# Kernel tuning notes

Measured on AMD Instinct MI355X. Metric: run time of the kernel, lower is better.

## Reference

```python
"""Hybrid diffusion / flow-matching backbone trunk over latent tokens with an un-noised context prefix.

Layer 0 (even): [2-D axial-rotary GQA | bidirectional RWKV-7] as parallel head groups sharing one
input projection and one output projection. Layer 1 (odd): bidirectional Mamba-2 SSD.
Every layer is followed by a PEER product-key expert FFN. Each sub-layer is pre-RMSNorm + adaLN
(shift, scale, gate from SiLU(c) for latent tokens, from SiLU(c_ctx) for context tokens).
Context tokens use the same weights and read only context; latent tokens read context + latent.

Inputs:  x (BATCH, SEQ, D_MODEL), c (BATCH, D_MODEL), ctx (BATCH, CTX_LEN, D_MODEL), c_ctx (D_MODEL,),
         plus per-layer weights (stacked over layers of the same type).
Output:  latent stream (BATCH, SEQ, D_MODEL).
"""
import math
import jax
import jax.numpy as jnp
from jax import lax

D_MODEL = 1024
BATCH = 8
SEQ = 2048
DEPTH = 2

GRID_W = 64
CTX_LEN = 256
N_EVEN = (DEPTH + 1) // 2
N_ODD = DEPTH // 2
N_MOD = 6
EPS = 1e-6
F32 = jnp.float32

A_HEADS = 8
A_KV_HEADS = 2
A_GROUP = A_HEADS // A_KV_HEADS
A_HEAD_DIM = 64
A_Q = A_HEADS * A_HEAD_DIM
A_KV = A_KV_HEADS * A_HEAD_DIM
A_IN = A_Q + 2 * A_KV
A_BLOCK = 128
ROPE_THETA = 10000.0

B_HEADS = 8
B_HEAD_DIM = 64
B_WIDTH = B_HEADS * B_HEAD_DIM
B_DECAY_LORA = 64
B_AAA_LORA = 64
B_GATE_LORA = 128
B_IN = 3 * B_WIDTH + B_DECAY_LORA + B_AAA_LORA + B_GATE_LORA
B_GN_EPS = 64e-5

EVEN_IN = A_IN + B_IN
EVEN_MIX = A_Q + B_WIDTH

C_INNER = 2 * D_MODEL
C_HEAD_DIM = 64
C_HEADS = C_INNER // C_HEAD_DIM
C_GROUPS = 4
C_STATE = 128
C_CONV = 3
C_CHUNK = 128
C_CONV_DIM = C_INNER + 2 * C_GROUPS * C_STATE
ODD_IN = C_INNER + C_CONV_DIM + 2 * C_HEADS

P_HEADS = 8
P_KEYS = 128
P_EXPERTS = P_KEYS * P_KEYS
P_KEY_DIM = 128
P_TOPK = 16
P_BLOCK = 128


def _rmsnorm(x, gain):
    xf = x.astype(F32)
    y = xf * lax.rsqrt(jnp.mean(xf * xf, axis=-1, keepdims=True) + EPS)
    return (y * gain.astype(F32)).astype(x.dtype)


def _axial_angles(rows):
    t = jnp.arange(rows * GRID_W)
    row = (t // GRID_W).astype(F32)
    col = (t % GRID_W).astype(F32)
    m = A_HEAD_DIM // 4
    inv = ROPE_THETA ** (-jnp.arange(m, dtype=F32) / m)
    return row[:, None] * inv, col[:, None] * inv


def _rope_half(x, ang):
    m = x.shape[-1] // 2
    x1, x2 = x[..., :m], x[..., m:]
    cos, sin = jnp.cos(ang), jnp.sin(ang)
    return jnp.concatenate([x1 * cos - x2 * sin, x2 * cos + x1 * sin], axis=-1)


def _rope_2d(x, ang_r, ang_c):
    shape = (ang_r.shape[0],) + (1,) * (x.ndim - 3) + (ang_r.shape[1],)
    xf = x.astype(F32)
    half = A_HEAD_DIM // 2
    out = jnp.concatenate([_rope_half(xf[..., :half], ang_r.reshape(shape)),
                           _rope_half(xf[..., half:], ang_c.reshape(shape))], axis=-1)
    return out.astype(x.dtype)


def _attend(q, k, v):
    s = jnp.einsum('bqhgd,bkhd->bhgqk', q, k, preferred_element_type=F32) * (A_HEAD_DIM ** -0.5)
    p = jax.nn.softmax(s, axis=-1).astype(v.dtype)
    return jnp.einsum('bhgqk,bkhd->bqhgd', p, v)


def _gqa_mixer(zc, zl, q_gain, k_gain, ang_r, ang_c, with_ctx):
    bsz, lc, _ = zc.shape
    seq = zl.shape[1]

    def qkv(z):
        n = z.shape[1]
        q = _rmsnorm(z[..., :A_Q].reshape(bsz, n, A_KV_HEADS, A_GROUP, A_HEAD_DIM), q_gain)
        k = _rmsnorm(z[..., A_Q:A_Q + A_KV].reshape(bsz, n, A_KV_HEADS, A_HEAD_DIM), k_gain)
        v = z[..., A_Q + A_KV:].reshape(bsz, n, A_KV_HEADS, A_HEAD_DIM)
        return q, k, v

    qc, kc, vc = qkv(zc)
    ql, kl, vl = qkv(zl)
    ql = _rope_2d(ql, ang_r, ang_c)
    kl = _rope_2d(kl, ang_r, ang_c)
    k_all = jnp.concatenate([kc, kl], axis=1)
    v_all = jnp.concatenate([vc, vl], axis=1)
    nb = seq // A_BLOCK
    qb = jnp.moveaxis(ql.reshape(bsz, nb, A_BLOCK, A_KV_HEADS, A_GROUP, A_HEAD_DIM), 1, 0)
    ol = lax.map(lambda qblk: _attend(qblk, k_all, v_all), qb)
    ol = jnp.moveaxis(ol, 0, 1).reshape(bsz, seq, A_Q)
    oc = _attend(qc, kc, vc).reshape(bsz, lc, A_Q) if with_ctx else None
    return oc, ol


def _centred_shift(z):
    zp = jnp.pad(z, ((0, 0), (1, 1), (0, 0)))
    return 0.5 * (zp[:, :-2] + zp[:, 2:])


def _seg_reverse(t, lc):
    return jnp.concatenate([jnp.flip(t[:, :lc], axis=1), jnp.flip(t[:, lc:], axis=1)], axis=1)


def _wkv7_scan(r, w, k, v, kk, a):
    def step(s, inp):
        r_t, w_t, k_t, v_t, kk_t, a_t = inp
        sa = jnp.einsum('bhvk,bhk->bhv', s, -kk_t)
        s = (s * w_t[:, :, None, :] + sa[..., None] * (kk_t * a_t)[:, :, None, :]
             + v_t[..., None] * k_t[:, :, None, :])
        return s, jnp.einsum('bhvk,bhk->bhv', s, r_t)
    s0 = jnp.zeros(r.shape[1:] + (r.shape[-1],), F32)
    _, out = lax.scan(step, s0, (r, w, k, v, kk, a))
    return out


def _head_groupnorm(y, w, b):
    mu = jnp.mean(y, axis=-1, keepdims=True)
    var = jnp.mean(jnp.square(y - mu), axis=-1, keepdims=True)
    return (y - mu) * lax.rsqrt(var + B_GN_EPS) * w + b


def _rwkv7_mixer(zc, zl, mu, w0, w2, a0, a2, g2, k_k, k_a, r_k, gn_w, gn_b):
    bsz, lc, _ = zc.shape
    z = jnp.concatenate([zc + mu * (_centred_shift(zc) - zc),
                         zl + mu * (_centred_shift(zl) - zl)], axis=1)
    ln = z.shape[1]
    o1, o2, o3 = B_WIDTH, 2 * B_WIDTH, 3 * B_WIDTH
    o4 = o3 + B_DECAY_LORA
    o5 = o4 + B_AAA_LORA
    r, k, v = z[..., :o1], z[..., o1:o2], z[..., o2:o3]
    wl, al, gl = z[..., o3:o4], z[..., o4:o5], z[..., o5:]

    def heads(t):
        return t.reshape(bsz, ln, B_HEADS, B_HEAD_DIM).astype(F32)

    rh, vh = heads(r), heads(v)
    kk = heads(k * k_k)
    kk = kk / jnp.maximum(jnp.sqrt(jnp.sum(kk * kk, axis=-1, keepdims=True)), 1e-12)
    rk = r_k.reshape(B_HEADS, B_HEAD_DIM).astype(F32)
    gw = gn_w.reshape(B_HEADS, B_HEAD_DIM).astype(F32)
    gb = gn_b.reshape(B_HEADS, B_HEAD_DIM).astype(F32)
    g = jax.nn.sigmoid(gl) @ g2
    wt = jnp.tanh(wl)
    y = jnp.zeros((bsz, ln, B_HEADS, B_HEAD_DIM), F32)
    for d in range(2):
        w = -jax.nn.softplus(-(w0[d] + wt @ w2[d])) - 0.5
        decay = heads(jnp.exp(-jnp.exp(w.astype(F32))))
        a_lin = jax.nn.sigmoid(a0[d] + al @ a2[d])
        kd = k * (1 + (a_lin - 1) * k_a)
        ah, kdh = heads(a_lin), heads(kd)
        if d == 0:
            order = lambda t: t
        else:
            order = lambda t: _seg_reverse(t, lc)
        seqs = [jnp.moveaxis(order(t), 1, 0) for t in (rh, decay, kdh, vh, kk, ah)]
        out = order(jnp.moveaxis(_wkv7_scan(*seqs), 0, 1))
        bonus = jnp.sum(rh * kdh * rk, axis=-1, keepdims=True) * vh
        y = y + _head_groupnorm(out, gw, gb) + bonus
    y = y.reshape(bsz, ln, B_WIDTH).astype(zc.dtype) * g
    return y[:, :lc], y[:, lc:]


def _even_mixer(zc, zl, q_gain, k_gain, mu, w0, w2, a0, a2, g2, k_k, k_a, r_k, gn_w, gn_b,
                ang_r, ang_c, with_ctx):
    oc, ol = _gqa_mixer(zc[..., :A_IN], zl[..., :A_IN], q_gain, k_gain, ang_r, ang_c, with_ctx)
    rc, rl = _rwkv7_mixer(zc[..., A_IN:], zl[..., A_IN:], mu, w0, w2, a0, a2, g2,
                          k_k, k_a, r_k, gn_w, gn_b)
    yl = jnp.concatenate([ol, rl], axis=-1)
    yc = jnp.concatenate([oc, rc], axis=-1) if with_ctx else None
    return yc, yl


def _dwconv_centred(z, w, b):
    k, ch = w.shape
    y = lax.conv_general_dilated(z, w[:, None, :].astype(z.dtype), window_strides=(1,),
                                 padding=[(k // 2, k // 2)],
                                 dimension_numbers=('NWC', 'WIO', 'NWC'),
                                 feature_group_count=ch)
    return y + b.astype(z.dtype)


def _ssd_chunked(x, dt, a, bm, cm):
    bsz, ln, nh, hp = x.shape
    ng, ns = bm.shape[2], bm.shape[3]
    nr = nh // ng
    q = C_CHUNK
    nc = ln // q
    xd = (x.astype(F32) * dt[..., None]).reshape(bsz, nc, q, ng, nr, hp)
    cum = jnp.cumsum((dt * a).reshape(bsz, nc, q, ng, nr), axis=2)
    bc = bm.astype(F32).reshape(bsz, nc, q, ng, ns)
    cc = cm.astype(F32).reshape(bsz, nc, q, ng, ns)
    lower = jnp.tril(jnp.ones((q, q), bool))[None, None, :, :, None, None]
    seg = cum[:, :, :, None] - cum[:, :, None, :]
    decay_ij = jnp.exp(jnp.where(lower, seg, -jnp.inf))
    cb = jnp.einsum('bcign,bcjgn->bcijg', cc, bc)
    y_diag = jnp.einsum('bcijgr,bcjgrp->bcigrp', cb[..., None] * decay_ij, xd)
    decay_end = jnp.exp(cum[:, :, -1:] - cum)
    states = jnp.einsum('bcjgn,bcjgr,bcjgrp->bcgrpn', bc, decay_end, xd)
    chunk_decay = jnp.exp(cum[:, :, -1])

    def step(s, inp):
        st, dec = inp
        return s * dec[..., None, None] + st, s

    s0 = jnp.zeros((bsz, ng, nr, hp, ns), F32)
    _, s_prev = lax.scan(step, s0, (jnp.moveaxis(states, 1, 0), jnp.moveaxis(chunk_decay, 1, 0)))
    s_prev = jnp.moveaxis(s_prev, 0, 1)
    y_off = jnp.einsum('bcign,bcgrpn,bcigr->bcigrp', cc, s_prev, jnp.exp(cum))
    return (y_diag + y_off).reshape(bsz, ln, nh, hp)


def _mamba2_mixer(zc, zl, conv_w, conv_b, dt_bias, a_log, d_skip, norm_w, with_ctx):
    bsz, lc, _ = zc.shape
    o1 = C_INNER
    o2 = C_INNER + C_CONV_DIM
    gn = C_GROUPS * C_STATE
    z_gate = jnp.concatenate([zc[..., :o1], zl[..., :o1]], axis=1)
    xbc = jnp.concatenate([jax.nn.silu(_dwconv_centred(zc[..., o1:o2], conv_w, conv_b)),
                           jax.nn.silu(_dwconv_centred(zl[..., o1:o2], conv_w, conv_b))], axis=1)
    dt_raw = jnp.concatenate([zc[..., o2:], zl[..., o2:]], axis=1).astype(F32)
    ln = xbc.shape[1]
    xs = xbc[..., :C_INNER].reshape(bsz, ln, C_HEADS, C_HEAD_DIM)
    bm = xbc[..., C_INNER:C_INNER + gn].reshape(bsz, ln, C_GROUPS, C_STATE)
    cm = xbc[..., C_INNER + gn:].reshape(bsz, ln, C_GROUPS, C_STATE)
    y = d_skip.astype(F32)[:, None] * xs.astype(F32)
    for d in range(2):
        dt = jax.nn.softplus(dt_raw[..., d * C_HEADS:(d + 1) * C_HEADS] + dt_bias[d].astype(F32))
        a = -jnp.exp(a_log[d].astype(F32))
        if d == 0:
            order = lambda t: t
        else:
            order = lambda t: _seg_reverse(t, lc)
        y = y + order(_ssd_chunked(order(xs), order(dt), a, order(bm), order(cm)))
    y = y.reshape(bsz, ln, C_INNER).astype(zc.dtype)
    if not with_ctx:
        y, z_gate = y[:, lc:], z_gate[:, lc:]
    n = y.shape[1]
    yg = (y * jax.nn.silu(z_gate)).reshape(bsz, n, C_GROUPS, C_INNER // C_GROUPS)
    yn = _rmsnorm(yg, norm_w.reshape(C_GROUPS, C_INNER // C_GROUPS)).reshape(bsz, n, C_INNER)
    if with_ctx:
        return yn[:, :lc], yn[:, lc:]
    return None, yn


def _peer(h, w_q, sub_keys, u_tab, v_tab):
    t_all, dm = h.shape

    def block(hb):
        n = hb.shape[0]
        q = (hb @ w_q).reshape(n, P_HEADS, 2, P_KEY_DIM)
        s = jnp.einsum('thpd,hpnd->thpn', q, sub_keys).astype(F32)
        sv, si = lax.top_k(s, P_TOPK)
        cand_s = (sv[:, :, 0, :, None] + sv[:, :, 1, None, :]).reshape(n, P_HEADS, P_TOPK * P_TOPK)
        cand_i = (si[:, :, 0, :, None] * P_KEYS + si[:, :, 1, None, :]).reshape(n, P_HEADS, P_TOPK * P_TOPK)
        best_s, pos = lax.top_k(cand_s, P_TOPK)
        idx = jnp.take_along_axis(cand_i, pos, axis=-1)
        gate = jax.nn.softmax(best_s, axis=-1)
        act = jax.nn.gelu(jnp.einsum('td,thkd->thk', hb, u_tab[idx]).astype(F32), approximate=False)
        coef = (gate * act).astype(hb.dtype)
        return jnp.einsum('thk,thkd->td', coef, v_tab[idx])

    out = lax.map(block, h.reshape(t_all // P_BLOCK, P_BLOCK, dm))
    return out.reshape(t_all, dm)


def setup_inputs(seed: int = 0) -> dict:
    key = jax.random.key(seed)
    ks = list(jax.random.split(key, 40))

    def nrm(shape, scale):
        return jax.random.normal(ks.pop(), shape, F32) * scale

    def unif(shape, lo, hi):
        return jax.random.uniform(ks.pop(), shape, F32, lo, hi)

    def gain(shape):
        return 1.0 + nrm(shape, 0.02)

    dt0 = jnp.exp(unif((N_ODD, 2, C_HEADS), math.log(1e-3), math.log(1e-1)))
    return {
        'x': nrm((BATCH, SEQ, D_MODEL), 1.0),
        'c': nrm((BATCH, D_MODEL), 1.0),
        'ctx': nrm((BATCH, CTX_LEN, D_MODEL), 1.0),
        'c_ctx': nrm((D_MODEL,), 1.0),
        'mod_w': nrm((DEPTH, D_MODEL, N_MOD * D_MODEL), 0.3 * D_MODEL ** -0.5),
        'mod_b': nrm((DEPTH, N_MOD * D_MODEL), 0.02),
        'norm1_g': gain((DEPTH, D_MODEL)),
        'norm2_g': gain((DEPTH, D_MODEL)),
        'ev_w_in': nrm((N_EVEN, D_MODEL, EVEN_IN), D_MODEL ** -0.5),
        'ev_w_out': nrm((N_EVEN, EVEN_MIX, D_MODEL), EVEN_MIX ** -0.5),
        'attn_q_gain': gain((N_EVEN, A_HEAD_DIM)),
        'attn_k_gain': gain((N_EVEN, A_HEAD_DIM)),
        'rw_mu': unif((N_EVEN, B_IN), 0.0, 1.0),
        'rw_w0': unif((N_EVEN, 2, B_WIDTH), -6.5, -1.0),
        'rw_w2': nrm((N_EVEN, 2, B_DECAY_LORA, B_WIDTH), 0.1),
        'rw_a0': nrm((N_EVEN, 2, B_WIDTH), 0.1),
        'rw_a2': nrm((N_EVEN, 2, B_AAA_LORA, B_WIDTH), 0.5 * B_AAA_LORA ** -0.5),
        'rw_g2': nrm((N_EVEN, B_GATE_LORA, B_WIDTH), B_GATE_LORA ** -0.5),
        'rw_k_k': 0.85 + nrm((N_EVEN, B_WIDTH), 0.02),
        'rw_k_a': gain((N_EVEN, B_WIDTH)),
        'rw_r_k': nrm((N_EVEN, B_WIDTH), 0.1),
        'rw_gn_w': gain((N_EVEN, B_WIDTH)),
        'rw_gn_b': nrm((N_EVEN, B_WIDTH), 0.02),
        'ssd_w_in': nrm((N_ODD, D_MODEL, ODD_IN), D_MODEL ** -0.5),
        'ssd_conv_w': nrm((N_ODD, C_CONV, C_CONV_DIM), C_CONV ** -0.5),
        'ssd_conv_b': nrm((N_ODD, C_CONV_DIM), 0.02),
        'ssd_dt_bias': dt0 + jnp.log(-jnp.expm1(-dt0)),
        'ssd_a_log': jnp.log(unif((N_ODD, 2, C_HEADS), 1.0, 16.0)),
        'ssd_d': gain((N_ODD, C_HEADS)),
        'ssd_norm_w': gain((N_ODD, C_INNER)),
        'ssd_w_out': nrm((N_ODD, C_INNER, D_MODEL), C_INNER ** -0.5),
        'peer_w_q': nrm((DEPTH, D_MODEL, P_HEADS * 2 * P_KEY_DIM), D_MODEL ** -0.5),
        'peer_keys': nrm((DEPTH, P_HEADS, 2, P_KEYS, P_KEY_DIM), P_KEY_DIM ** -0.5),
        'peer_u': nrm((DEPTH, P_EXPERTS, D_MODEL), D_MODEL ** -0.5),
        'peer_v': nrm((DEPTH, P_EXPERTS, D_MODEL), P_HEADS ** -0.5),
    }


def reference(x, c, ctx, c_ctx, mod_w, mod_b, norm1_g, norm2_g, ev_w_in, ev_w_out,
              attn_q_gain, attn_k_gain, rw_mu, rw_w0, rw_w2, rw_a0, rw_a2, rw_g2, rw_k_k,
              rw_k_a, rw_r_k, rw_gn_w, rw_gn_b, ssd_w_in, ssd_conv_w, ssd_conv_b, ssd_dt_bias,
              ssd_a_log, ssd_d, ssd_norm_w, ssd_w_out, peer_w_q, peer_keys, peer_u, peer_v):
    bsz, seq, dm = x.shape
    lc = ctx.shape[1]
    rows = seq // GRID_W
    ang_r, ang_c = _axial_angles(rows)
    xl, xc = x, ctx
    for i in range(DEPTH):
        last = i == DEPTH - 1
        j = i // 2
        ml = (jax.nn.silu(c) @ mod_w[i] + mod_b[i]).reshape(bsz, 1, N_MOD, dm)
        mc = (jax.nn.silu(c_ctx) @ mod_w[i] + mod_b[i]).reshape(1, 1, N_MOD, dm)
        hl = _rmsnorm(xl, norm1_g[i]) * (1 + ml[:, :, 1]) + ml[:, :, 0]
        hc = _rmsnorm(xc, norm1_g[i]) * (1 + mc[:, :, 1]) + mc[:, :, 0]
        if i % 2 == 0:
            yc, yl = _even_mixer(hc @ ev_w_in[j], hl @ ev_w_in[j], attn_q_gain[j], attn_k_gain[j],
                                 rw_mu[j], rw_w0[j], rw_w2[j], rw_a0[j], rw_a2[j], rw_g2[j],
                                 rw_k_k[j], rw_k_a[j], rw_r_k[j], rw_gn_w[j], rw_gn_b[j],
                                 ang_r, ang_c, not last)
            w_out = ev_w_out[j]
        else:
            yc, yl = _mamba2_mixer(hc @ ssd_w_in[j], hl @ ssd_w_in[j], ssd_conv_w[j], ssd_conv_b[j],
                                   ssd_dt_bias[j], ssd_a_log[j], ssd_d[j], ssd_norm_w[j], not last)
            w_out = ssd_w_out[j]
        xl = xl + ml[:, :, 2] * (yl @ w_out)
        hl2 = _rmsnorm(xl, norm2_g[i]) * (1 + ml[:, :, 4]) + ml[:, :, 3]
        if last:
            f = _peer(hl2.reshape(-1, dm), peer_w_q[i], peer_keys[i], peer_u[i], peer_v[i])
            xl = xl + ml[:, :, 5] * f.reshape(bsz, seq, dm)
        else:
            xc = xc + mc[:, :, 2] * (yc @ w_out)
            hc2 = _rmsnorm(xc, norm2_g[i]) * (1 + mc[:, :, 4]) + mc[:, :, 3]
            f = _peer(jnp.concatenate([hc2.reshape(-1, dm), hl2.reshape(-1, dm)], axis=0),
                      peer_w_q[i], peer_keys[i], peer_u[i], peer_v[i])
            n_ctx_tok = bsz * lc
            xc = xc + mc[:, :, 5] * f[:n_ctx_tok].reshape(bsz, lc, dm)
            xl = xl + ml[:, :, 5] * f[n_ctx_tok:].reshape(bsz, seq, dm)
    return xl
```

## Files before the change

### kernel.hip

```cpp
#include <hip/hip_runtime.h>
#include <hip/hip_cooperative_groups.h>
#include <stdint.h>
#include <string.h>
#include <stdio.h>
namespace cg = cooperative_groups;

#define DI __device__ __forceinline__
typedef unsigned short bf16_t;
typedef short bf16x8 __attribute__((ext_vector_type(8)));
typedef float f32x16 __attribute__((ext_vector_type(16)));

constexpr int NB = 8, SEQ = 2048, LC = 256, LT = 2304, NTOK = 18432, DM = 1024;
constexpr int NTHR = 512;

constexpr size_t OFF_UB = 0;
constexpr size_t OFF_VB = OFF_UB + 33554432;
constexpr size_t OFF_WIN0 = OFF_VB + 33554432;
constexpr size_t OFF_WOUT0 = OFF_WIN0 + 5242880;
constexpr size_t OFF_WIN1 = OFF_WOUT0 + 3145728;
constexpr size_t OFF_WOUT1 = OFF_WIN1 + 10747904;
constexpr size_t OFF_WQ = OFF_WOUT1 + 4194304;
constexpr size_t OFF_KEYS = OFF_WQ + 8388608;
constexpr size_t OFF_W2C = OFF_KEYS + 1048576;
constexpr size_t OFF_A2C = OFF_W2C + 131072;
constexpr size_t OFF_G2T = OFF_A2C + 131072;
constexpr size_t OFF_MOD = OFF_G2T + 131072;
constexpr size_t OFF_X = OFF_MOD + 442368;
constexpr size_t OFF_H = OFF_X + 75497472;
constexpr size_t OFF_BIG = OFF_H + 37748736;
constexpr size_t B_Z0 = 0;
constexpr size_t B_DEC = 0;
constexpr size_t B_G = 75497472;
constexpr size_t B_QN = 94371840;
constexpr size_t B_KN = B_QN + 18874368;
constexpr size_t B_VT = B_KN + 4718592;
constexpr size_t B_R = B_VT + 4718592;
constexpr size_t B_KB = B_R + 18874368;
constexpr size_t B_KK = B_KB + 18874368;
constexpr size_t B_V = B_KK + 18874368;
constexpr size_t B_AL = B_V + 18874368;
constexpr size_t B_AW = B_AL + 37748736;
constexpr size_t B_AA = B_AW + 2359296;
constexpr size_t B_AG = B_AA + 2359296;
constexpr size_t B_YMIX = B_AG + 4718592;
constexpr size_t B_L0END = B_YMIX + 56623104;
constexpr size_t B_QP = 0;
constexpr size_t B_S = 75497472;
constexpr size_t B_EI = B_S + 150994944;
constexpr size_t B_EG = B_EI + 9437184;
constexpr size_t B_PEND = B_EG + 9437184;
constexpr size_t B_ZG = 0;
constexpr size_t B_ZX = 75497472;
constexpr size_t B_Y = B_ZX;
constexpr size_t B_DT = B_ZX + 113246208;
constexpr size_t B_XBC = B_DT + 4718592;
constexpr size_t B_YN = B_XBC;
constexpr size_t B_L1END = B_XBC + 113246208;
constexpr size_t BIG_SZ = B_L1END > B_L0END ? (B_L1END > B_PEND ? B_L1END : B_PEND) : (B_L0END > B_PEND ? B_L0END : B_PEND);
constexpr size_t WS_NEED = OFF_BIG + BIG_SZ;
static_assert(WS_NEED <= 536870912, "workspace too large");

constexpr int SMEM_BYTES = 157696;

struct P {
  const float *x, *c, *ctx, *c_ctx, *mod_w, *mod_b, *n1g, *n2g, *ev_w_in, *ev_w_out, *qg, *kg, *mu, *w0, *w2, *a0, *a2, *g2,
      *k_k, *k_a, *r_k, *gn_w, *gn_b, *ssd_w_in, *conv_w, *conv_b, *dt_bias, *a_log, *ssd_d, *ssd_nw, *ssd_w_out, *pwq, *pkeys,
      *pu, *pv;
  float* out;
  char* ws;
};

DI bf16_t f2bf(float f) {
  unsigned u = __float_as_uint(f);
  u += 0x7fffu + ((u >> 16) & 1u);
  return (bf16_t)(u >> 16);
}
DI float bf2f(bf16_t b) { return __uint_as_float(((unsigned)b) << 16); }
DI unsigned pack2(float a, float b) { return (unsigned)f2bf(a) | ((unsigned)f2bf(b) << 16); }
DI float lo2f(unsigned u) { return __uint_as_float(u << 16); }
DI float hi2f(unsigned u) { return __uint_as_float(u & 0xffff0000u); }
DI void unpack8(const uint4& r, float* v) {
  v[0] = lo2f(r.x); v[1] = hi2f(r.x); v[2] = lo2f(r.y); v[3] = hi2f(r.y);
  v[4] = lo2f(r.z); v[5] = hi2f(r.z); v[6] = lo2f(r.w); v[7] = hi2f(r.w);
}
DI uint4 pack8(const float* v) {
  uint4 r; r.x = pack2(v[0], v[1]); r.y = pack2(v[2], v[3]); r.z = pack2(v[4], v[5]); r.w = pack2(v[6], v[7]);
  return r;
}
DI float shx_(float v, int off, int lane) {
  return __builtin_bit_cast(float, __builtin_amdgcn_ds_bpermute((lane ^ off) << 2, __builtin_bit_cast(int, v)));
}
DI float shup_(float v, int off, int lane) {
  return __builtin_bit_cast(float, __builtin_amdgcn_ds_bpermute((lane - off) << 2, __builtin_bit_cast(int, v)));
}
#define SHX(v, o) shx_((v), (o), lane)
DI float wave_sum_(float v, int lane) {
#pragma unroll
  for (int o = 32; o > 0; o >>= 1) v += shx_(v, o, lane);
  return v;
}
#define wave_sum(v) wave_sum_((v), lane)
DI float dpp_f(float v, const int ctrl_sel) {
  int x = __builtin_bit_cast(int, v);
  int y;
  if (ctrl_sel == 0) y = __builtin_amdgcn_mov_dpp(x, 0xB1, 0xF, 0xF, true);
  else if (ctrl_sel == 1) y = __builtin_amdgcn_mov_dpp(x, 0x4E, 0xF, 0xF, true);
  else y = __builtin_amdgcn_mov_dpp(x, 0x141, 0xF, 0xF, true);
  return __builtin_bit_cast(float, y);
}
DI float reduce8(float v) {
  v += dpp_f(v, 0);
  v += dpp_f(v, 1);
  v += dpp_f(v, 2);
  return v;
}
DI float wave_sum_dpp(float v, int lane) {
  v += dpp_f(v, 0);
  v += dpp_f(v, 1);
  v += dpp_f(v, 2);
  v += __builtin_bit_cast(float, __builtin_amdgcn_mov_dpp(__builtin_bit_cast(int, v), 0x140, 0xF, 0xF, true));
  v += shx_(v, 16, lane);
  v += shx_(v, 32, lane);
  return v;
}
typedef float f32x2 __attribute__((ext_vector_type(2)));
DI void cvt16_fp8(const uint4& w, float* f) {
  f32x2 t;
  t = __builtin_amdgcn_cvt_pk_f32_fp8((int)w.x, false); f[0] = t.x; f[1] = t.y;
  t = __builtin_amdgcn_cvt_pk_f32_fp8((int)w.x, true); f[2] = t.x; f[3] = t.y;
  t = __builtin_amdgcn_cvt_pk_f32_fp8((int)w.y, false); f[4] = t.x; f[5] = t.y;
  t = __builtin_amdgcn_cvt_pk_f32_fp8((int)w.y, true); f[6] = t.x; f[7] = t.y;
  t = __builtin_amdgcn_cvt_pk_f32_fp8((int)w.z, false); f[8] = t.x; f[9] = t.y;
  t = __builtin_amdgcn_cvt_pk_f32_fp8((int)w.z, true); f[10] = t.x; f[11] = t.y;
  t = __builtin_amdgcn_cvt_pk_f32_fp8((int)w.w, false); f[12] = t.x; f[13] = t.y;
  t = __builtin_amdgcn_cvt_pk_f32_fp8((int)w.w, true); f[14] = t.x; f[15] = t.y;
}
DI float sigmoidf_(float x) { return 1.f / (1.f + __expf(-x)); }
DI float siluf_(float x) { return x / (1.f + __expf(-x)); }
DI float softplusf_(float y) { return fmaxf(y, 0.f) + log1pf(__expf(-fabsf(y))); }
DI int scanpos(int d, int pp) { return d ? (pp < LC ? LC - 1 - pp : LT + LC - 1 - pp) : pp; }
DI int rowmod(int n) { int b = n / LT; int pos = n - b * LT; return pos < LC ? 8 : b; }
DI const float* xin_row(const P& p, int n) {
  int b = n / LT, pos = n - b * LT;
  return pos < LC ? p.ctx + ((size_t)(b * LC + pos)) * DM : p.x + ((size_t)(b * SEQ + pos - LC)) * DM;
}

template <class Epi>
DI void gemm_tile(const int TIDX, const bf16_t* __restrict__ A, int lda, const bf16_t* __restrict__ Bt, int ldb, int K, int m0, int n0,
                  Epi epi, char* smem) {
  bf16_t* As = (bf16_t*)smem;
  bf16_t* Bs = As + 2 * 256 * 72;
  const int tid = TIDX, lane = tid & 63, wave = tid >> 6;
  const int wm = wave >> 1, wn = wave & 1;
  const int r = lane & 31, h8 = lane >> 5;
  f32x16 acc[2][2];
#pragma unroll
  for (int i = 0; i < 2; i++)
#pragma unroll
    for (int j = 0; j < 2; j++)
#pragma unroll
      for (int q = 0; q < 16; q++) acc[i][j][q] = 0.f;
  const int lrow = tid >> 3, lch = tid & 7;
  const bf16_t* Ap = A + (size_t)(m0 + lrow) * lda + lch * 8;
  const bf16_t* Bp = Bt + (size_t)(n0 + lrow) * ldb + lch * 8;
  const size_t sa = (size_t)64 * lda, sb_ = (size_t)64 * ldb;
  uint4 ra0 = *(const uint4*)(Ap), ra1 = *(const uint4*)(Ap + sa), ra2 = *(const uint4*)(Ap + 2 * sa), ra3 = *(const uint4*)(Ap + 3 * sa);
  uint4 rb0 = *(const uint4*)(Bp), rb1 = *(const uint4*)(Bp + sb_);
  __syncthreads();
  {
    bf16_t* Aw = As + lrow * 72 + lch * 8;
    bf16_t* Bw = Bs + lrow * 72 + lch * 8;
    *(uint4*)(Aw) = ra0; *(uint4*)(Aw + 64 * 72) = ra1; *(uint4*)(Aw + 128 * 72) = ra2; *(uint4*)(Aw + 192 * 72) = ra3;
    *(uint4*)(Bw) = rb0; *(uint4*)(Bw + 64 * 72) = rb1;
  }
  __syncthreads();
  const int nk = K >> 6;
  for (int kt = 0; kt < nk; kt++) {
    const int cur = kt & 1;
    const bool more = kt + 1 < nk;
    if (more) {
      const bf16_t* Aq = Ap + (kt + 1) * 64;
      const bf16_t* Bq = Bp + (kt + 1) * 64;
      ra0 = *(const uint4*)(Aq); ra1 = *(const uint4*)(Aq + sa); ra2 = *(const uint4*)(Aq + 2 * sa); ra3 = *(const uint4*)(Aq + 3 * sa);
      rb0 = *(const uint4*)(Bq); rb1 = *(const uint4*)(Bq + sb_);
    }
    const bf16_t* Ac = As + cur * 256 * 72 + (wm * 64 + r) * 72 + h8 * 8;
    const bf16_t* Bc = Bs + cur * 128 * 72 + (wn * 64 + r) * 72 + h8 * 8;
#pragma unroll
    for (int ks = 0; ks < 4; ks++) {
      bf16x8 a0 = *(const bf16x8*)(Ac + ks * 16);
      bf16x8 a1 = *(const bf16x8*)(Ac + 32 * 72 + ks * 16);
      bf16x8 b0 = *(const bf16x8*)(Bc + ks * 16);
      bf16x8 b1 = *(const bf16x8*)(Bc + 32 * 72 + ks * 16);
      acc[0][0] = __builtin_amdgcn_mfma_f32_32x32x16_bf16(a0, b0, acc[0][0], 0, 0, 0);
      acc[0][1] = __builtin_amdgcn_mfma_f32_32x32x16_bf16(a0, b1, acc[0][1], 0, 0, 0);
      acc[1][0] = __builtin_amdgcn_mfma_f32_32x32x16_bf16(a1, b0, acc[1][0], 0, 0, 0);
      acc[1][1] = __builtin_amdgcn_mfma_f32_32x32x16_bf16(a1, b1, acc[1][1], 0, 0, 0);
    }
    if (more) {
      const int nx = cur ^ 1;
      bf16_t* Aw = As + nx * 256 * 72 + lrow * 72 + lch * 8;
      bf16_t* Bw = Bs + nx * 128 * 72 + lrow * 72 + lch * 8;
      *(uint4*)(Aw) = ra0; *(uint4*)(Aw + 64 * 72) = ra1; *(uint4*)(Aw + 128 * 72) = ra2; *(uint4*)(Aw + 192 * 72) = ra3;
      *(uint4*)(Bw) = rb0; *(uint4*)(Bw + 64 * 72) = rb1;
    }
    __syncthreads();
  }
#pragma unroll
  for (int mt = 0; mt < 2; mt++)
#pragma unroll
    for (int nt = 0; nt < 2; nt++)
#pragma unroll
      for (int q = 0; q < 16; q++) {
        int m = m0 + wm * 64 + mt * 32 + (q & 3) + 8 * (q >> 2) + 4 * h8;
        int n = n0 + wn * 64 + nt * 32 + r;
        epi(m, n, acc[mt][nt][q]);
      }
}

DI void tconv(const int TIDX, const float* __restrict__ src, int lds_, int K, int N, bf16_t* __restrict__ dst, int ldd, int koff, int bid,
              int nb, char* smem) {
  float* t = (float*)smem;
  const int tn = N >> 6, tk = K >> 6;
  for (int tile = bid; tile < tk * tn; tile += nb) {
    const int k0 = (tile / tn) * 64, n0 = (tile % tn) * 64;
    __syncthreads();
    for (int e = TIDX; e < 4096; e += NTHR) {
      int kk = e >> 6, nn = e & 63;
      t[kk * 65 + nn] = src[(size_t)(k0 + kk) * lds_ + n0 + nn];
    }
    __syncthreads();
    for (int e = TIDX; e < 4096; e += NTHR) {
      int nn = e >> 6, kk = e & 63;
      dst[(size_t)(n0 + nn) * ldd + koff + k0 + kk] = f2bf(t[kk * 65 + nn]);
    }
  }
}
DI void conv_flat(const int TIDX, const float* __restrict__ src, bf16_t* __restrict__ dst, size_t count, int bid, int nb) {
  const size_t n4 = count >> 2;
  for (size_t i = (size_t)bid * NTHR + TIDX; i < n4; i += (size_t)nb * NTHR) {
    float4 v = ((const float4*)src)[i];
    uint2 o; o.x = pack2(v.x, v.y); o.y = pack2(v.z, v.w);
    ((uint2*)dst)[i] = o;
  }
}
DI void conv_fp8(const int TIDX, const float* __restrict__ src, unsigned char* __restrict__ dst, float* __restrict__ scl, int bid, int nb) {
  const int lane = TIDX & 63, wave = TIDX >> 6;
  for (int row = bid * 8 + wave; row < 16384; row += nb * 8) {
    const float* sp = src + (size_t)row * 1024 + lane * 16;
    float4 v0 = *(const float4*)(sp), v1 = *(const float4*)(sp + 4), v2 = *(const float4*)(sp + 8), v3 = *(const float4*)(sp + 12);
    float am = fmaxf(fmaxf(fmaxf(fabsf(v0.x), fabsf(v0.y)), fmaxf(fabsf(v0.z), fabsf(v0.w))),
                     fmaxf(fmaxf(fabsf(v1.x), fabsf(v1.y)), fmaxf(fabsf(v1.z), fabsf(v1.w))));
    am = fmaxf(am, fmaxf(fmaxf(fmaxf(fabsf(v2.x), fabsf(v2.y)), fmaxf(fabsf(v2.z), fabsf(v2.w))),
                         fmaxf(fmaxf(fabsf(v3.x), fabsf(v3.y)), fmaxf(fabsf(v3.z), fabsf(v3.w)))));
#pragma unroll
    for (int o = 32; o > 0; o >>= 1) am = fmaxf(am, shx_(am, o, lane));
    const float sc = am > 0.f ? 224.f / am : 1.f;
    if (lane == 0) scl[row] = am > 0.f ? am * (1.f / 224.f) : 1.f;
    uint4 o;
    int t = 0;
    t = __builtin_amdgcn_cvt_pk_fp8_f32(v0.x * sc, v0.y * sc, t, false); t = __builtin_amdgcn_cvt_pk_fp8_f32(v0.z * sc, v0.w * sc, t, true); o.x = (unsigned)t;
    t = __builtin_amdgcn_cvt_pk_fp8_f32(v1.x * sc, v1.y * sc, t, false); t = __builtin_amdgcn_cvt_pk_fp8_f32(v1.z * sc, v1.w * sc, t, true); o.y = (unsigned)t;
    t = __builtin_amdgcn_cvt_pk_fp8_f32(v2.x * sc, v2.y * sc, t, false); t = __builtin_amdgcn_cvt_pk_fp8_f32(v2.z * sc, v2.w * sc, t, true); o.z = (unsigned)t;
    t = __builtin_amdgcn_cvt_pk_fp8_f32(v3.x * sc, v3.y * sc, t, false); t = __builtin_amdgcn_cvt_pk_fp8_f32(v3.z * sc, v3.w * sc, t, true); o.w = (unsigned)t;
    *(uint4*)(dst + (size_t)row * 1024 + lane * 16) = o;
  }
}
DI void mod_gemv(const int TIDX, const P& p, int bid, int nb, char* smem) {
  float* sc = (float*)smem;
  float* red = sc + 9 * 1024;
  float* modo = (float*)(p.ws + OFF_MOD);
  for (int task = bid; task < 192; task += nb) {
    const int l = task / 96, j0 = (task % 96) * 64;
    __syncthreads();
    for (int e = TIDX; e < 9 * 1024; e += NTHR) {
      int rr = e >> 10, k = e & 1023;
      float v = rr < 8 ? p.c[rr * 1024 + k] : p.c_ctx[k];
      sc[e] = v / (1.f + expf(-v));
    }
    __syncthreads();
    const int kg = TIDX >> 6, col = TIDX & 63;
    float acc[9];
#pragma unroll
    for (int q = 0; q < 9; q++) acc[q] = 0.f;
    const float* W = p.mod_w + (size_t)l * 1024 * 6144 + j0 + col;
#pragma unroll 4
    for (int k = kg * 128; k < kg * 128 + 128; ++k) {
      float w = W[(size_t)k * 6144];
#pragma unroll
      for (int q = 0; q < 9; q++) acc[q] += sc[q * 1024 + k] * w;
    }
#pragma unroll
    for (int q = 0; q < 9; q++) red[(kg * 9 + q) * 64 + col] = acc[q];
    __syncthreads();
    for (int e = TIDX; e < 9 * 64; e += NTHR) {
      int rr = e >> 6, cc = e & 63;
      float s = p.mod_b[l * 6144 + j0 + cc];
#pragma unroll
      for (int g = 0; g < 8; g++) s += red[(g * 9 + rr) * 64 + cc];
      modo[(size_t)(l * 9 + rr) * 6144 + j0 + cc] = s;
    }
  }
}

DI void norm_rows(const int TIDX, const P& p, int layer, int which, bool from_input, bool latent_only, int bid, int nb) {
  const int lane = TIDX & 63, wave = TIDX >> 6;
  const float* mod = (const float*)(p.ws + OFF_MOD);
  const float* X = (const float*)(p.ws + OFF_X);
  bf16_t* H = (bf16_t*)(p.ws + OFF_H);
  const float* g = (which ? p.n2g : p.n1g) + layer * 1024;
  for (int n = bid * 8 + wave; n < NTOK; n += nb * 8) {
    int b = n / LT, pos = n - b * LT;
    if (latent_only && pos < LC) continue;
    const float* src = from_input ? xin_row(p, n) : X + (size_t)n * DM;
    float4 v[4];
    float ss = 0.f;
#pragma unroll
    for (int i = 0; i < 4; i++) {
      v[i] = *(const float4*)(src + i * 256 + lane * 4);
      ss += v[i].x * v[i].x + v[i].y * v[i].y + v[i].z * v[i].z + v[i].w * v[i].w;
    }
    ss = wave_sum(ss);
    const float rs = rsqrtf(ss * (1.f / 1024.f) + 1e-6f);
    const int rr = pos < LC ? 8 : b;
    const float* msc = mod + (size_t)(layer * 9 + rr) * 6144 + (which ? 4 : 1) * 1024;
    const float* msh = mod + (size_t)(layer * 9 + rr) * 6144 + (which ? 3 : 0) * 1024;
#pragma unroll
    for (int i = 0; i < 4; i++) {
      int idx = i * 256 + lane * 4;
      float4 gg = *(const float4*)(g + idx), sc = *(const float4*)(msc + idx), sh = *(const float4*)(msh + idx);
      float y0 = v[i].x * rs * gg.x * (1.f + sc.x) + sh.x;
      float y1 = v[i].y * rs * gg.y * (1.f + sc.y) + sh.y;
      float y2 = v[i].z * rs * gg.z * (1.f + sc.z) + sh.z;
      float y3 = v[i].w * rs * gg.w * (1.f + sc.w) + sh.w;
      uint2 o; o.x = pack2(y0, y1); o.y = pack2(y2, y3);
      *(uint2*)(H + (size_t)n * DM + idx) = o;
    }
  }
}

DI void rope8(float* v, int e, int t, int lane) {
  const int half = e >> 2, isx2 = (e >> 1) & 1, ibase = (e & 1) * 8;
  const float posf = half ? (float)(t & 63) : (float)(t >> 6);
#pragma unroll
  for (int j = 0; j < 8; j++) {
    float pv = SHX(v[j], 2);
    float inv = exp2f(-(float)(ibase + j) * 0.83048202f);
    float ang = posf * inv;
    float rev = ang * 0.15915494309f;
    rev -= floorf(rev);
    float sn = __builtin_amdgcn_sinf(rev), cs = __builtin_amdgcn_cosf(rev);
    v[j] = isx2 ? (v[j] * cs + pv * sn) : (v[j] * cs - pv * sn);
  }
}
DI void prep0(const int TIDX, const P& p, int bid, int nb) {
  char* big = p.ws + OFF_BIG;
  const bf16_t* Z = (const bf16_t*)(big + B_Z0);
  bf16_t* QN = (bf16_t*)(big + B_QN); bf16_t* KN = (bf16_t*)(big + B_KN); bf16_t* VT = (bf16_t*)(big + B_VT);
  bf16_t* R = (bf16_t*)(big + B_R); bf16_t* KB = (bf16_t*)(big + B_KB); bf16_t* KK = (bf16_t*)(big + B_KK);
  bf16_t* V = (bf16_t*)(big + B_V); bf16_t* AW = (bf16_t*)(big + B_AW); bf16_t* AA = (bf16_t*)(big + B_AA);
  bf16_t* AG = (bf16_t*)(big + B_AG);
  const int lane = TIDX & 63, wave = TIDX >> 6;
  for (int n = bid * 8 + wave; n < NTOK; n += nb * 8) {
    const int b = n / LT, pos = n - b * LT;
    const bool lat = pos >= LC;
    const int t = pos - LC;
    const bf16_t* zr = Z + (size_t)n * 2560;
    {
      const int head = lane >> 3, e = lane & 7;
      uint4 raw = *(const uint4*)(zr + head * 64 + e * 8);
      float v[8]; unpack8(raw, v);
      float ss = 0.f;
#pragma unroll
      for (int j = 0; j < 8; j++) ss += v[j] * v[j];
      ss += SHX(ss, 1); ss += SHX(ss, 2); ss += SHX(ss, 4);
      const float rs = rsqrtf(ss * (1.f / 64.f) + 1e-6f);
#pragma unroll
      for (int j = 0; j < 8; j++) v[j] = v[j] * rs * p.qg[e * 8 + j];
      if (lat) rope8(v, e, t, lane);
#pragma unroll
      for (int j = 0; j < 8; j++) v[j] *= 0.18033688011f;
      *(uint4*)(QN + ((size_t)(b * 8 + head) * LT + pos) * 64 + e * 8) = pack8(v);
    }
    {
      const int hh = (lane >> 3) & 3, e = lane & 7;
      uint4 raw = make_uint4(0, 0, 0, 0);
      if (lane < 32) raw = *(const uint4*)(zr + 512 + hh * 64 + e * 8);
      float v[8]; unpack8(raw, v);
      float kv[8];
      float ss = 0.f;
#pragma unroll
      for (int j = 0; j < 8; j++) ss += v[j] * v[j];
      ss += SHX(ss, 1); ss += SHX(ss, 2); ss += SHX(ss, 4);
      const float rs = rsqrtf(ss * (1.f / 64.f) + 1e-6f);
#pragma unroll
      for (int j = 0; j < 8; j++) kv[j] = v[j] * rs * p.kg[e * 8 + j];
      if (lat) rope8(kv, e, t, lane);
      if (lane < 16) {
        *(uint4*)(KN + ((size_t)(b * 2 + hh) * LT + pos) * 64 + e * 8) = pack8(kv);
      } else if (lane < 32) {
        const int kvh = hh - 2;
#pragma unroll
        for (int j = 0; j < 8; j++) VT[((size_t)(b * 2 + kvh) * 64 + e * 8 + j) * LT + pos] = f2bf(v[j]);
      }
    }
    const bool hasp = (pos != 0 && pos != LC), hasn = (pos != LC - 1 && pos != LT - 1);
    const bf16_t* zc = zr + 768;
#pragma unroll
    for (int i = 0; i < 7; i++) {
      const int j = i * 256 + lane * 4;
      uint2 cu = *(const uint2*)(zc + j);
      uint2 pu = make_uint2(0, 0), nu = make_uint2(0, 0);
      if (hasp) pu = *(const uint2*)(zc - 2560 + j);
      if (hasn) nu = *(const uint2*)(zc + 2560 + j);
      float4 m4 = *(const float4*)(p.mu + j);
      float cv[4] = {lo2f(cu.x), hi2f(cu.x), lo2f(cu.y), hi2f(cu.y)};
      float pv[4] = {lo2f(pu.x), hi2f(pu.x), lo2f(pu.y), hi2f(pu.y)};
      float nv[4] = {lo2f(nu.x), hi2f(nu.x), lo2f(nu.y), hi2f(nu.y)};
      float mm[4] = {m4.x, m4.y, m4.z, m4.w};
      float zm[4];
#pragma unroll
      for (int q = 0; q < 4; q++) zm[q] = cv[q] + mm[q] * (0.5f * (pv[q] + nv[q]) - cv[q]);
      if (i < 6) {
        const int cc = (i & 1) * 256 + lane * 4;
        const int head = cc >> 6, within = cc & 63;
        const size_t oidx = ((size_t)(b * 8 + head) * LT + pos) * 64 + within;
        uint2 o; o.x = pack2(zm[0], zm[1]); o.y = pack2(zm[2], zm[3]);
        if (i < 2) {
          *(uint2*)(R + oidx) = o;
        } else if (i < 4) {
          *(uint2*)(KB + oidx) = o;
          float4 kk4 = *(const float4*)(p.k_k + cc);
          float k0 = zm[0] * kk4.x, k1 = zm[1] * kk4.y, k2 = zm[2] * kk4.z, k3 = zm[3] * kk4.w;
          float ss = k0 * k0 + k1 * k1 + k2 * k2 + k3 * k3;
          ss += SHX(ss, 1); ss += SHX(ss, 2); ss += SHX(ss, 4); ss += SHX(ss, 8);
          const float inv = 1.f / fmaxf(sqrtf(ss), 1e-12f);
          uint2 o2; o2.x = pack2(k0 * inv, k1 * inv); o2.y = pack2(k2 * inv, k3 * inv);
          *(uint2*)(KK + oidx) = o2;
        } else {
          *(uint2*)(V + oidx) = o;
        }
      } else {
        if (lane < 16) {
          uint2 o; o.x = pack2(tanhf(zm[0]), tanhf(zm[1])); o.y = pack2(tanhf(zm[2]), tanhf(zm[3]));
          *(uint2*)(AW + (size_t)n * 64 + lane * 4) = o;
        } else if (lane < 32) {
          uint2 o; o.x = pack2(zm[0], zm[1]); o.y = pack2(zm[2], zm[3]);
          *(uint2*)(AA + (size_t)n * 64 + (lane - 16) * 4) = o;
        } else {
          uint2 o; o.x = pack2(sigmoidf_(zm[0]), sigmoidf_(zm[1])); o.y = pack2(sigmoidf_(zm[2]), sigmoidf_(zm[3]));
          *(uint2*)(AG + (size_t)n * 128 + (lane - 32) * 4) = o;
        }
      }
    }
  }
}

DI void wkv_task(const int TIDX, const P& p, int task, char* smem) {
  char* big = p.ws + OFF_BIG;
  const int d = task & 1, h = (task >> 1) & 7, b = task >> 4;
  const bf16_t* R = (const bf16_t*)(big + B_R); const bf16_t* KB = (const bf16_t*)(big + B_KB);
  const bf16_t* KK = (const bf16_t*)(big + B_KK); const bf16_t* V = (const bf16_t*)(big + B_V);
  const bf16_t* AL = (const bf16_t*)(big + B_AL) + (size_t)d * NB * 8 * LT * 64;
  const float* DEC = (const float*)(big + B_DEC) + (size_t)d * NB * 8 * LT * 64;
  const bf16_t* G = (const bf16_t*)(big + B_G);
  bf16_t* YM = (bf16_t*)(big + B_YMIX);
  float* bufs = (float*)smem;
  float* outb = bufs + 2 * 6 * 1024;
  const int tid = TIDX, lane = tid & 63;
  const int row = tid >> 3, ks = tid & 7;
  const int ls = tid >> 5, li = (tid & 31) * 2;
  const size_t hb = (size_t)(b * 8 + h) * LT;
  const float ka0 = p.k_a[h * 64 + li], ka1 = p.k_a[h * 64 + li + 1];
  float S[8];
#pragma unroll
  for (int j = 0; j < 8; j++) S[j] = 0.f;
  float pr[12];
  auto gload = [&](int chunk) {
    const int pos = scanpos(d, chunk * 16 + ls);
    const size_t e0 = (hb + pos) * 64 + li;
    unsigned r2 = *(const unsigned*)(R + e0), k2 = *(const unsigned*)(KB + e0), kk2 = *(const unsigned*)(KK + e0);
    unsigned v2 = *(const unsigned*)(V + e0), a2 = *(const unsigned*)(AL + e0);
    float2 dc = *(const float2*)(DEC + e0);
    float a_0 = lo2f(a2), a_1 = hi2f(a2);
    pr[0] = lo2f(r2); pr[1] = hi2f(r2);
    pr[2] = dc.x; pr[3] = dc.y;
    pr[4] = lo2f(k2) * (1.f + (a_0 - 1.f) * ka0); pr[5] = hi2f(k2) * (1.f + (a_1 - 1.f) * ka1);
    pr[6] = lo2f(v2); pr[7] = hi2f(v2);
    pr[8] = -lo2f(kk2); pr[9] = -hi2f(kk2);
    pr[10] = lo2f(kk2) * a_0; pr[11] = hi2f(kk2) * a_1;
  };
  auto lstore = [&](int bufi) {
    float* bb = bufs + bufi * 6 * 1024 + ls * 64 + li;
#pragma unroll
    for (int q = 0; q < 6; q++) *(float2*)(bb + q * 1024) = make_float2(pr[2 * q], pr[2 * q + 1]);
  };
  __syncthreads();
  gload(0);
  lstore(0);
  __syncthreads();
  const int nch = LT / 16;
  for (int ch = 0; ch < nch; ch++) {
    const int cur = ch & 1;
    if (ch + 1 < nch) gload(ch + 1);
    const float* bb = bufs + cur * 6 * 1024;
#pragma unroll 4
    for (int s = 0; s < 16; s++) {
      const float* q0 = bb + s * 64 + ks * 8;
      float4 kn0 = *(const float4*)(q0 + 4 * 1024), kn1 = *(const float4*)(q0 + 4 * 1024 + 4);
      float sa = S[0] * kn0.x + S[1] * kn0.y + S[2] * kn0.z + S[3] * kn0.w + S[4] * kn1.x + S[5] * kn1.y + S[6] * kn1.z +
                 S[7] * kn1.w;
      sa = reduce8(sa);
      const float vv = bb[3 * 1024 + s * 64 + row];
      float4 dc0 = *(const float4*)(q0 + 1 * 1024), dc1 = *(const float4*)(q0 + 1 * 1024 + 4);
      float4 bb0 = *(const float4*)(q0 + 5 * 1024), bb1 = *(const float4*)(q0 + 5 * 1024 + 4);
      float4 kd0 = *(const float4*)(q0 + 2 * 1024), kd1 = *(const float4*)(q0 + 2 * 1024 + 4);
      S[0] = S[0] * dc0.x + sa * bb0.x + vv * kd0.x;
      S[1] = S[1] * dc0.y + sa * bb0.y + vv * kd0.y;
      S[2] = S[2] * dc0.z + sa * bb0.z + vv * kd0.z;
      S[3] = S[3] * dc0.w + sa * bb0.w + vv * kd0.w;
      S[4] = S[4] * dc1.x + sa * bb1.x + vv * kd1.x;
      S[5] = S[5] * dc1.y + sa * bb1.y + vv * kd1.y;
      S[6] = S[6] * dc1.z + sa * bb1.z + vv * kd1.z;
      S[7] = S[7] * dc1.w + sa * bb1.w + vv * kd1.w;
      float4 r0 = *(const float4*)(q0), r1 = *(const float4*)(q0 + 4);
      float o = S[0] * r0.x + S[1] * r0.y + S[2] * r0.z + S[3] * r0.w + S[4] * r1.x + S[5] * r1.y + S[6] * r1.z + S[7] * r1.w;
      o = reduce8(o);
      if (ks == 0) outb[s * 64 + row] = o;
    }
    __syncthreads();
    {
      const int pos = scanpos(d, ch * 16 + ls);
      const int n = b * LT + pos;
      const float o0 = outb[ls * 64 + li], o1 = outb[ls * 64 + li + 1];
      float sm = o0 + o1;
#pragma unroll
      for (int off = 1; off < 32; off <<= 1) sm += SHX(sm, off);
      const float mean = sm * (1.f / 64.f);
      const float d0 = o0 - mean, d1 = o1 - mean;
      float vs = d0 * d0 + d1 * d1;
#pragma unroll
      for (int off = 1; off < 32; off <<= 1) vs += SHX(vs, off);
      const float rstd = rsqrtf(vs * (1.f / 64.f) + 64e-5f);
      const int c0 = h * 64 + li;
      float bs = bb[0 * 1024 + ls * 64 + li] * bb[2 * 1024 + ls * 64 + li] * p.r_k[c0] +
                 bb[0 * 1024 + ls * 64 + li + 1] * bb[2 * 1024 + ls * 64 + li + 1] * p.r_k[c0 + 1];
#pragma unroll
      for (int off = 1; off < 32; off <<= 1) bs += SHX(bs, off);
      const float v0 = bb[3 * 1024 + ls * 64 + li], v1 = bb[3 * 1024 + ls * 64 + li + 1];
      const unsigned g2 = *(const unsigned*)(G + (size_t)n * 512 + c0);
      const float y0 = (d0 * rstd * p.gn_w[c0] + p.gn_b[c0] + bs * v0) * lo2f(g2);
      const float y1 = (d1 * rstd * p.gn_w[c0 + 1] + p.gn_b[c0 + 1] + bs * v1) * hi2f(g2);
      *(unsigned*)(YM + (size_t)n * 1536 + 512 + d * 512 + c0) = pack2(y0, y1);
    }
    if (ch + 1 < nch) lstore(cur ^ 1);
    __syncthreads();
  }
}

DI void attn_task(const int TIDX, const P& p, int task, char* smem) {
  char* big = p.ws + OFF_BIG;
  int b, head, qt;
  if (task < 512) { qt = 1 + (task & 7); head = (task >> 3) & 7; b = task >> 6; }
  else { int t2 = task - 512; qt = 0; head = t2 & 7; b = t2 >> 3; }
  const int kvh = head >> 2;
  const int nkt = (qt == 0 ? 256 : LT) / 64;
  bf16_t* Ks = (bf16_t*)smem;
  bf16_t* Vs = Ks + 2 * 64 * 72;
  const bf16_t* Kg = (const bf16_t*)(big + B_KN) + (size_t)(b * 2 + kvh) * LT * 64;
  const bf16_t* Vg = (const bf16_t*)(big + B_VT) + (size_t)(b * 2 + kvh) * 64 * LT;
  const bf16_t* QN = (const bf16_t*)(big + B_QN);
  bf16_t* YM = (bf16_t*)(big + B_YMIX);
  const int tid = TIDX, lane = tid & 63, wave = tid >> 6;
  const int r = lane & 31, h8 = lane >> 5;
  const int q0 = qt * 256 + wave * 32;
  bf16x8 qf[4];
#pragma unroll
  for (int kk = 0; kk < 4; kk++)
    qf[kk] = *(const bf16x8*)(QN + ((size_t)(b * 8 + head) * LT + q0 + r) * 64 + kk * 16 + h8 * 8);
  f32x16 o0, o1;
#pragma unroll
  for (int q = 0; q < 16; q++) { o0[q] = 0.f; o1[q] = 0.f; }
  float m = -1e30f, l = 0.f;
  const int lr = tid >> 3, lc = tid & 7;
  uint4 kreg = *(const uint4*)(Kg + (size_t)lr * 64 + lc * 8);
  uint4 vreg = *(const uint4*)(Vg + (size_t)lr * LT + lc * 8);
  __syncthreads();
  *(uint4*)(Ks + lr * 72 + lc * 8) = kreg;
  *(uint4*)(Vs + lr * 72 + lc * 8) = vreg;
  __syncthreads();
  for (int kt = 0; kt < nkt; kt++) {
    const int cur = kt & 1;
    if (kt + 1 < nkt) {
      kreg = *(const uint4*)(Kg + (size_t)((kt + 1) * 64 + lr) * 64 + lc * 8);
      vreg = *(const uint4*)(Vg + (size_t)lr * LT + (kt + 1) * 64 + lc * 8);
    }
    const bf16_t* Kc = Ks + cur * 64 * 72;
    const bf16_t* Vc = Vs + cur * 64 * 72;
    f32x16 s0, s1;
#pragma unroll
    for (int q = 0; q < 16; q++) { s0[q] = 0.f; s1[q] = 0.f; }
#pragma unroll
    for (int kk = 0; kk < 4; kk++) {
      bf16x8 a0 = *(const bf16x8*)(Kc + r * 72 + kk * 16 + h8 * 8);
      bf16x8 a1 = *(const bf16x8*)(Kc + (32 + r) * 72 + kk * 16 + h8 * 8);
      s0 = __builtin_amdgcn_mfma_f32_32x32x16_bf16(a0, qf[kk], s0, 0, 0, 0);
      s1 = __builtin_amdgcn_mfma_f32_32x32x16_bf16(a1, qf[kk], s1, 0, 0, 0);
    }
    float mx = s0[0];
#pragma unroll
    for (int q = 1; q < 16; q++) mx = fmaxf(mx, s0[q]);
#pragma unroll
    for (int q = 0; q < 16; q++) mx = fmaxf(mx, s1[q]);
    mx = fmaxf(mx, SHX(mx, 32));
    const float mnew = fmaxf(m, mx);
    const float alpha = exp2f(m - mnew);
    float sum = 0.f;
#pragma unroll
    for (int q = 0; q < 16; q++) { s0[q] = exp2f(s0[q] - mnew); sum += s0[q]; }
#pragma unroll
    for (int q = 0; q < 16; q++) { s1[q] = exp2f(s1[q] - mnew); sum += s1[q]; }
    l = l * alpha + sum;
    m = mnew;
#pragma unroll
    for (int q = 0; q < 16; q++) { o0[q] *= alpha; o1[q] *= alpha; }
#pragma unroll
    for (int t = 0; t < 2; t++) {
#pragma unroll
      for (int s = 0; s < 2; s++) {
        union { bf16x8 v; unsigned u[4]; } pf;
#pragma unroll
        for (int q = 0; q < 4; q++) {
          float x0 = t ? s1[8 * s + 2 * q] : s0[8 * s + 2 * q];
          float x1 = t ? s1[8 * s + 2 * q + 1] : s0[8 * s + 2 * q + 1];
          pf.u[q] = pack2(x0, x1);
        }
        const int kb = 32 * t + 16 * s + 4 * h8;
        union { bf16x8 v; uint2 u[2]; } v0, v1;
        v0.u[0] = *(const uint2*)(Vc + r * 72 + kb);
        v0.u[1] = *(const uint2*)(Vc + r * 72 + kb + 8);
        v1.u[0] = *(const uint2*)(Vc + (32 + r) * 72 + kb);
        v1.u[1] = *(const uint2*)(Vc + (32 + r) * 72 + kb + 8);
        o0 = __builtin_amdgcn_mfma_f32_32x32x16_bf16(v0.v, pf.v, o0, 0, 0, 0);
        o1 = __builtin_amdgcn_mfma_f32_32x32x16_bf16(v1.v, pf.v, o1, 0, 0, 0);
      }
    }
    if (kt + 1 < nkt) {
      *(uint4*)(Ks + (cur ^ 1) * 64 * 72 + lr * 72 + lc * 8) = kreg;
      *(uint4*)(Vs + (cur ^ 1) * 64 * 72 + lr * 72 + lc * 8) = vreg;
    }
    __syncthreads();
  }
  l += SHX(l, 32);
  const float inv = 1.f / l;
  bf16_t* orow = YM + (size_t)(b * LT + q0 + r) * 1536 + head * 64;
#pragma unroll
  for (int g4 = 0; g4 < 4; g4++) {
    uint2 w0, w1;
    w0.x = pack2(o0[4 * g4] * inv, o0[4 * g4 + 1] * inv); w0.y = pack2(o0[4 * g4 + 2] * inv, o0[4 * g4 + 3] * inv);
    w1.x = pack2(o1[4 * g4] * inv, o1[4 * g4 + 1] * inv); w1.y = pack2(o1[4 * g4 + 2] * inv, o1[4 * g4 + 3] * inv);
    *(uint2*)(orow + 8 * g4 + 4 * h8) = w0;
    *(uint2*)(orow + 32 + 8 * g4 + 4 * h8) = w1;
  }
}

DI void route_task(const int TIDX, const P& p, int n0, char* smem) {
  char* big = p.ws + OFF_BIG;
  const float* S = (const float*)(big + B_S);
  int* EI = (int*)(big + B_EI);
  float* EG = (float*)(big + B_EG);
  float* sc = (float*)smem;
  float* sv = sc + 256 * 129;
  unsigned char* si = (unsigned char*)(sv + 256 * 16);
  const int tid = TIDX;
  __syncthreads();
  for (int e = tid; e < 256 * 128; e += NTHR) {
    int row = e >> 7, j = e & 127;
    sc[row * 129 + j] = S[(size_t)n0 * 2048 + e];
  }
  __syncthreads();
  if (tid < 256) {
    const float* rowp = sc + tid * 129;
    float pv = __builtin_inff();
    int pi = -1;
    for (int k = 0; k < 16; k++) {
      float bv = -__builtin_inff();
      int bi = 0;
      for (int j = 0; j < 128; j++) {
        float x = rowp[j];
        bool elig = (x < pv) || (x == pv && j > pi);
        if (elig && x > bv) { bv = x; bi = j; }
      }
      sv[tid * 16 + k] = bv;
      si[tid * 16 + k] = (unsigned char)bi;
      pv = bv; pi = bi;
    }
  }
  __syncthreads();
  if (tid < 128) {
    const int tl = tid >> 3, head = tid & 7;
    const int r0 = tl * 16 + head * 2, r1 = r0 + 1;
    const float* a = sv + r0 * 16;
    const float* bq = sv + r1 * 16;
    float* eg = sc + tid * 17;
    const int n = n0 + tl;
    float pv = __builtin_inff();
    int pc = -1;
    float mx = 0.f, sum = 0.f;
    for (int k = 0; k < 16; k++) {
      float bv = -__builtin_inff();
      int bc = 0;
      for (int i = 0; i < 16; i++) {
        const int jn = 16 / (i + 1);
        const float ai = a[i];
        for (int j = 0; j < jn; j++) {
          float x = ai + bq[j];
          int c = i * 16 + j;
          bool elig = (x < pv) || (x == pv && c > pc);
          if (elig && x > bv) { bv = x; bc = c; }
        }
      }
      if (k == 0) mx = bv;
      float ev = __expf(bv - mx);
      sum += ev;
      eg[k] = ev;
      EI[(size_t)n * 128 + head * 16 + k] = (int)si[r0 * 16 + (bc >> 4)] * 128 + (int)si[r1 * 16 + (bc & 15)];
      pv = bv; pc = bc;
    }
    const float inv = 1.f / sum;
    for (int k = 0; k < 16; k++) EG[(size_t)n * 128 + head * 16 + k] = eg[k] * inv;
  }
}


DI int f2ord(float f) { int s = __float_as_int(f); return s ^ ((s >> 31) & 0x7fffffff); }
DI float ord2f(int s) { return __int_as_float(s ^ ((s >> 31) & 0x7fffffff)); }
DI void ce_desc(int& a, int& b) { int hi = max(a, b), lo = min(a, b); a = hi; b = lo; }
template <int N>
DI void bsort_desc(int* v) {
#pragma unroll
  for (int k = 2; k <= N; k <<= 1)
#pragma unroll
    for (int j = k >> 1; j > 0; j >>= 1)
#pragma unroll
      for (int i = 0; i < N; i++) {
        const int l = i ^ j;
        if (l > i) {
          if ((i & k) == 0) ce_desc(v[i], v[l]); else ce_desc(v[l], v[i]);
        }
      }
}
DI void merge16(int* a, const int* b) {
#pragma unroll
  for (int i = 0; i < 16; i++) a[i] = max(a[i], b[15 - i]);
#pragma unroll
  for (int j = 8; j > 0; j >>= 1)
#pragma unroll
    for (int i = 0; i < 16; i++) {
      const int l = i ^ j;
      if (l > i) ce_desc(a[i], a[l]);
    }
}
DI void top16_of_64(int* v) {
  bsort_desc<16>(v); bsort_desc<16>(v + 16); bsort_desc<16>(v + 32); bsort_desc<16>(v + 48);
  merge16(v, v + 16); merge16(v + 32, v + 48); merge16(v, v + 32);
}
DI void route2_task(const int TIDX, const P& p, int layer, int m0, int head, char* smem) {
  char* big = p.ws + OFF_BIG;
  const bf16_t* QP = (const bf16_t*)(big + B_QP);
  int* EI = (int*)(big + B_EI);
  float* EG = (float*)(big + B_EG);
  bf16_t* Ks = (bf16_t*)smem;
  unsigned char* sidx = (unsigned char*)(Ks + 256 * 136);
  const bf16_t* keys = (const bf16_t*)(p.ws + OFF_KEYS) + (size_t)(layer * 16 + head * 2) * 128 * 128;
  const int tid = TIDX, lane = tid & 63, wave = tid >> 6;
  const int r = lane & 31, h8 = lane >> 5;
  __syncthreads();
  {
    const int row = tid >> 1, half = tid & 1;
#pragma unroll
    for (int q = 0; q < 8; q++)
      *(uint4*)(Ks + row * 136 + half * 64 + q * 8) = *(const uint4*)(keys + (size_t)row * 128 + half * 64 + q * 8);
  }
  __syncthreads();
  const int tok = m0 + wave * 32 + r;
  int la[16], lb[16];
#pragma unroll
  for (int pp = 0; pp < 2; pp++) {
    bf16x8 qf[8];
#pragma unroll
    for (int ks = 0; ks < 8; ks++)
      qf[ks] = *(const bf16x8*)(QP + (size_t)tok * 2048 + head * 256 + pp * 128 + ks * 16 + h8 * 8);
    int v[64];
#pragma unroll
    for (int kt = 0; kt < 4; kt++) {
      f32x16 acc;
#pragma unroll
      for (int q = 0; q < 16; q++) acc[q] = 0.f;
#pragma unroll
      for (int ks = 0; ks < 8; ks++) {
        bf16x8 a = *(const bf16x8*)(Ks + (pp * 128 + kt * 32 + r) * 136 + ks * 16 + h8 * 8);
        acc = __builtin_amdgcn_mfma_f32_32x32x16_bf16(a, qf[ks], acc, 0, 0, 0);
      }
#pragma unroll
      for (int q = 0; q < 16; q++) v[kt * 16 + q] = (f2ord(acc[q]) & ~127) | (kt * 32 + (q & 3) + 8 * (q >> 2) + 4 * h8);
    }
    top16_of_64(v);
    int pr[16];
#pragma unroll
    for (int i = 0; i < 16; i++) pr[i] = __builtin_amdgcn_ds_bpermute((lane ^ 32) << 2, v[i]);
    merge16(v, pr);
#pragma unroll
    for (int i = 0; i < 16; i++) { if (pp == 0) la[i] = v[i]; else lb[i] = v[i]; }
  }
  {
    unsigned* sw = (unsigned*)(sidx + tid * 32);
#pragma unroll
    for (int i = 0; i < 4; i++) {
      sw[i] = (la[4 * i] & 127) | ((la[4 * i + 1] & 127) << 8) | ((la[4 * i + 2] & 127) << 16) | ((la[4 * i + 3] & 127) << 24);
      sw[4 + i] = (lb[4 * i] & 127) | ((lb[4 * i + 1] & 127) << 8) | ((lb[4 * i + 2] & 127) << 16) | ((lb[4 * i + 3] & 127) << 24);
    }
  }
  float fa[16], fb[16];
#pragma unroll
  for (int i = 0; i < 16; i++) { fa[i] = ord2f(la[i]); fb[i] = ord2f(lb[i]); }
  int c[64];
  {
    int cnt = 0;
#pragma unroll
    for (int i = 0; i < 16; i++)
#pragma unroll
      for (int j = 0; j < 16; j++)
        if ((i + 1) * (j + 1) <= 16) { c[cnt] = (f2ord(fa[i] + fb[j]) & ~255) | (i * 16 + j); cnt++; }
#pragma unroll
    for (int q = 50; q < 64; q++) c[q] = (int)0x80000000;
  }
  top16_of_64(c);
  const float mx = ord2f(c[0]);
  float ev[16], sum = 0.f;
#pragma unroll
  for (int k = 0; k < 16; k++) { ev[k] = __expf(ord2f(c[k]) - mx); sum += ev[k]; }
  const float inv = 1.f / sum;
  const size_t ob = (size_t)tok * 128 + head * 16;
#pragma unroll
  for (int k = 0; k < 16; k++) {
    const int code = c[k] & 255;
    const int ia = sidx[tid * 32 + (code >> 4)], ib = sidx[tid * 32 + 16 + (code & 15)];
    if (h8 == 0) EI[ob + k] = ia * 128 + ib; else EG[ob + k] = ev[k] * inv;
  }
}

DI void peer_gather(const int TIDX, const P& p, int layer, bool last, int bid, int nb, const bool dry) {
  char* big = p.ws + OFF_BIG;
  const int* EI = (const int*)(big + B_EI);
  const float* EG = (const float*)(big + B_EG);
  const unsigned char* UB = (const unsigned char*)(p.ws + OFF_UB);
  const unsigned char* VB = (const unsigned char*)(p.ws + OFF_VB);
  const float* US = (const float*)(p.ws + OFF_UB + 16777216);
  const float* VS = (const float*)(p.ws + OFF_VB + 16777216);
  const bf16_t* H = (const bf16_t*)(p.ws + OFF_H);
  const float* X = (const float*)(p.ws + OFF_X);
  bf16_t* Hw = dry ? (bf16_t*)(big + B_QP) : (bf16_t*)(p.ws + OFF_H);
  float* Xw = dry ? (float*)(big + B_S) : (float*)(p.ws + OFF_X);
  const float* mod = (const float*)(p.ws + OFF_MOD);
  const int lane = TIDX & 63, wave = TIDX >> 6;
  for (int n = bid * 8 + wave; n < NTOK; n += nb * 8) {
    const int b = n / LT, pos = n - b * LT;
    if (last && pos < LC) continue;
    float hv[16];
    {
      uint4 h0 = *(const uint4*)(H + (size_t)n * DM + lane * 16);
      uint4 h1 = *(const uint4*)(H + (size_t)n * DM + lane * 16 + 8);
      unpack8(h0, hv); unpack8(h1, hv + 8);
    }
    const int id_lo = EI[(size_t)n * 128 + lane], id_hi = EI[(size_t)n * 128 + 64 + lane];
    const float g_lo = EG[(size_t)n * 128 + lane], g_hi = EG[(size_t)n * 128 + 64 + lane];
    const float us_lo = US[id_lo], us_hi = US[id_hi], vs_lo = VS[id_lo], vs_hi = VS[id_hi];
    float act_lo = 0.f, act_hi = 0.f;
#pragma unroll 1
    for (int half = 0; half < 2; half++) {
      const int idv = half ? id_hi : id_lo;
      float actv = 0.f;
#pragma unroll 8
      for (int e = 0; e < 64; e++) {
        const int id = __builtin_amdgcn_readlane(idv, e);
        const uint4 w = *(const uint4*)(UB + (size_t)id * 1024 + lane * 16);
        float uv[16];
        cvt16_fp8(w, uv);
        float d0 = 0.f, d1 = 0.f;
#pragma unroll
        for (int j = 0; j < 8; j++) { d0 += hv[j] * uv[j]; d1 += hv[8 + j] * uv[8 + j]; }
        const float dsum = wave_sum_dpp(d0 + d1, lane);
        if (lane == e) actv = dsum;
      }
      if (half) act_hi = actv; else act_lo = actv;
    }
    act_lo *= us_lo; act_hi *= us_hi;
    const float cf_lo = g_lo * 0.5f * act_lo * (1.f + erff(act_lo * 0.70710678f)) * vs_lo;
    const float cf_hi = g_hi * 0.5f * act_hi * (1.f + erff(act_hi * 0.70710678f)) * vs_hi;
    float acc[16];
#pragma unroll
    for (int j = 0; j < 16; j++) acc[j] = 0.f;
#pragma unroll 1
    for (int half = 0; half < 2; half++) {
      const int idv = half ? id_hi : id_lo;
      const float cfv = half ? cf_hi : cf_lo;
#pragma unroll 8
      for (int e = 0; e < 64; e++) {
        const int id = __builtin_amdgcn_readlane(idv, e);
        const float cf = __builtin_bit_cast(float, __builtin_amdgcn_readlane(__builtin_bit_cast(int, cfv), e));
        const uint4 w = *(const uint4*)(VB + (size_t)id * 1024 + lane * 16);
        float uv[16];
        cvt16_fp8(w, uv);
#pragma unroll
        for (int j = 0; j < 16; j++) acc[j] += cf * uv[j];
      }
    }
    const int rr = pos < LC ? 8 : b;
    const float* gate = mod + (size_t)(layer * 9 + rr) * 6144 + 5 * 1024 + lane * 16;
    const float* xr = X + (size_t)n * DM + lane * 16;
    float xo[16];
#pragma unroll
    for (int q = 0; q < 4; q++) {
      float4 x0 = *(const float4*)(xr + q * 4), g0 = *(const float4*)(gate + q * 4);
      xo[q * 4 + 0] = x0.x + g0.x * acc[q * 4 + 0]; xo[q * 4 + 1] = x0.y + g0.y * acc[q * 4 + 1];
      xo[q * 4 + 2] = x0.z + g0.z * acc[q * 4 + 2]; xo[q * 4 + 3] = x0.w + g0.w * acc[q * 4 + 3];
    }
    if (last) {
      float* orow = p.out + ((size_t)(b * SEQ + pos - LC)) * DM + lane * 16;
#pragma unroll
      for (int q = 0; q < 4; q++) *(float4*)(orow + q * 4) = make_float4(xo[q * 4], xo[q * 4 + 1], xo[q * 4 + 2], xo[q * 4 + 3]);
    } else {
      float ss = 0.f;
#pragma unroll
      for (int j = 0; j < 16; j++) ss += xo[j] * xo[j];
      ss = wave_sum(ss);
      const float rs = rsqrtf(ss * (1.f / 1024.f) + 1e-6f);
      const float* g = p.n1g + (layer + 1) * 1024 + lane * 16;
      const float* msc = mod + (size_t)((layer + 1) * 9 + rr) * 6144 + 1 * 1024 + lane * 16;
      const float* msh = mod + (size_t)((layer + 1) * 9 + rr) * 6144 + lane * 16;
      float* xw = Xw + (size_t)n * DM + lane * 16;
#pragma unroll
      for (int q = 0; q < 4; q++) *(float4*)(xw + q * 4) = make_float4(xo[q * 4], xo[q * 4 + 1], xo[q * 4 + 2], xo[q * 4 + 3]);
      float y[16];
#pragma unroll
      for (int j = 0; j < 16; j++) y[j] = xo[j] * rs * g[j] * (1.f + msc[j]) + msh[j];
      *(uint4*)(Hw + (size_t)n * DM + lane * 16) = pack8(y);
      *(uint4*)(Hw + (size_t)n * DM + lane * 16 + 8) = pack8(y + 8);
    }
  }
}

DI void conv_phase(const int TIDX, const P& p, int bid, int nb) {
  char* big = p.ws + OFF_BIG;
  const bf16_t* ZX = (const bf16_t*)(big + B_ZX);
  bf16_t* XBC = (bf16_t*)(big + B_XBC);
  const int total = NTOK * 384;
  for (int it = bid * NTHR + TIDX; it < total; it += nb * NTHR) {
    const int n = it / 384, c8 = (it - n * 384) * 8;
    const int b = n / LT, pos = n - b * LT;
    const bool hasp = (pos != 0 && pos != LC), hasn = (pos != LC - 1 && pos != LT - 1);
    const bf16_t* zc = ZX + (size_t)n * 3072 + c8;
    uint4 cu = *(const uint4*)zc, pu = make_uint4(0, 0, 0, 0), nu = make_uint4(0, 0, 0, 0);
    if (hasp) pu = *(const uint4*)(zc - 3072);
    if (hasn) nu = *(const uint4*)(zc + 3072);
    float cv[8], pv[8], nv[8], y[8];
    unpack8(cu, cv); unpack8(pu, pv); unpack8(nu, nv);
#pragma unroll
    for (int j = 0; j < 8; j++) {
      float a = p.conv_b[c8 + j] + p.conv_w[c8 + j] * pv[j] + p.conv_w[3072 + c8 + j] * cv[j] + p.conv_w[6144 + c8 + j] * nv[j];
      y[j] = siluf_(a);
    }
    *(uint4*)(XBC + (size_t)n * 3072 + c8) = pack8(y);
  }
}

DI void ssd_task(const int TIDX, const P& p, int task, char* smem) {
  char* big = p.ws + OFF_BIG;
  const int b = task >> 5, h = task & 31, g = h >> 3;
  bf16_t* Cs = (bf16_t*)smem;
  bf16_t* Bs = Cs + 128 * 136;
  bf16_t* BT = Bs + 128 * 136;
  bf16_t* xT = BT + 128 * 136;
  bf16_t* sb = xT + 64 * 136;
  float* cum = (float*)(sb + 64 * 136);
  float* dtv = cum + 128;
  const bf16_t* XBC = (const bf16_t*)(big + B_XBC);
  const float* DT = (const float*)(big + B_DT);
  bf16_t* Y = (bf16_t*)(big + B_Y);
  const int tid = TIDX, lane = tid & 63, wave = tid >> 6;
  const int r = lane & 31, h8 = lane >> 5;
  const float dskip = p.ssd_d[h];
  for (int d = 0; d < 2; d++) {
    const float a = -expf(p.a_log[d * 32 + h]);
    const float bias = p.dt_bias[d * 32 + h];
    f32x16 sacc;
#pragma unroll
    for (int q = 0; q < 16; q++) sacc[q] = 0.f;
    __syncthreads();
    for (int e = tid; e < 64 * 136; e += NTHR) sb[e] = 0;
    for (int c = 0; c < 18; c++) {
      __syncthreads();
      if (wave == 0) {
        const int i0 = lane * 2, i1 = i0 + 1;
        const int p0 = scanpos(d, c * 128 + i0), p1 = scanpos(d, c * 128 + i1);
        const float dt0 = softplusf_(DT[(size_t)(b * LT + p0) * 64 + d * 32 + h] + bias);
        const float dt1 = softplusf_(DT[(size_t)(b * LT + p1) * 64 + d * 32 + h] + bias);
        const float a0 = a * dt0, a1 = a0 + a * dt1;
        float tot = a1;
#pragma unroll
        for (int off = 1; off < 64; off <<= 1) {
          float t = shup_(tot, off, lane);
          if (lane >= off) tot += t;
        }
        const float excl = tot - a1;
        cum[i0] = excl + a0; cum[i1] = excl + a1;
        dtv[i0] = dt0; dtv[i1] = dt1;
      }
      __syncthreads();
      const float cl = cum[127];
      {
        const int j = tid >> 2, part = tid & 3;
        const int pos = scanpos(d, c * 128 + j);
        const bf16_t* rowp = XBC + (size_t)(b * LT + pos) * 3072;
        const float wj = __expf(cl - cum[j]) * dtv[j];
#pragma unroll
        for (int q = 0; q < 4; q++) {
          const int col = part * 32 + q * 8;
          uint4 cvv = *(const uint4*)(rowp + 2560 + g * 128 + col);
          *(uint4*)(Cs + j * 136 + col) = cvv;
          uint4 bvv = *(const uint4*)(rowp + 2048 + g * 128 + col);
          *(uint4*)(Bs + j * 136 + col) = bvv;
          float bf[8]; unpack8(bvv, bf);
#pragma unroll
          for (int e = 0; e < 8; e++) BT[(col + e) * 136 + j] = f2bf(bf[e] * wj);
        }
#pragma unroll
        for (int q = 0; q < 2; q++) {
          const int col = part * 16 + q * 8;
          uint4 xv = *(const uint4*)(rowp + h * 64 + col);
          const bf16_t* xe = (const bf16_t*)&xv;
#pragma unroll
          for (int e = 0; e < 8; e++) xT[(col + e) * 136 + j] = xe[e];
        }
      }
      __syncthreads();
      const int it = wave >> 1;
      f32x16 G0, G1;
#pragma unroll
      for (int q = 0; q < 16; q++) { G0[q] = 0.f; G1[q] = 0.f; }
      {
        const int jt0 = (wave & 1) * 2, jt1 = jt0 + 1;
        if (jt0 <= it) {
#pragma unroll
          for (int ks = 0; ks < 8; ks++) {
            bf16x8 av = *(const bf16x8*)(Cs + (it * 32 + r) * 136 + ks * 16 + h8 * 8);
            bf16x8 b0 = *(const bf16x8*)(Bs + (jt0 * 32 + r) * 136 + ks * 16 + h8 * 8);
            G0 = __builtin_amdgcn_mfma_f32_32x32x16_bf16(av, b0, G0, 0, 0, 0);
            if (jt1 <= it) {
              bf16x8 b1 = *(const bf16x8*)(Bs + (jt1 * 32 + r) * 136 + ks * 16 + h8 * 8);
              G1 = __builtin_amdgcn_mfma_f32_32x32x16_bf16(av, b1, G1, 0, 0, 0);
            }
          }
        }
      }
      __syncthreads();
      {
        bf16_t* Ms = Bs;
        const int jt0 = (wave & 1) * 2;
        const int j0 = jt0 * 32 + r, j1 = j0 + 32;
        const float cj0 = cum[j0], cj1 = cum[j1], dj0 = dtv[j0], dj1 = dtv[j1];
#pragma unroll
        for (int q = 0; q < 16; q++) {
          const int i = it * 32 + (q & 3) + 8 * (q >> 2) + 4 * h8;
          const float ci = cum[i];
          float m0 = (j0 <= i) ? G0[q] * __expf(ci - cj0) * dj0 : 0.f;
          float m1 = (j1 <= i) ? G1[q] * __expf(ci - cj1) * dj1 : 0.f;
          Ms[i * 136 + j0] = f2bf(m0);
          Ms[i * 136 + j1] = f2bf(m1);
        }
      }
      __syncthreads();
      {
        const bf16_t* Ms = Bs;
        const int pt = wave & 1;
        f32x16 yd, yo;
#pragma unroll
        for (int q = 0; q < 16; q++) { yd[q] = 0.f; yo[q] = 0.f; }
#pragma unroll
        for (int ks = 0; ks < 8; ks++) {
          if (ks < (it + 1) * 2) {
            bf16x8 av = *(const bf16x8*)(Ms + (it * 32 + r) * 136 + ks * 16 + h8 * 8);
            bf16x8 bv = *(const bf16x8*)(xT + (pt * 32 + r) * 136 + ks * 16 + h8 * 8);
            yd = __builtin_amdgcn_mfma_f32_32x32x16_bf16(av, bv, yd, 0, 0, 0);
          }
          bf16x8 cv = *(const bf16x8*)(Cs + (it * 32 + r) * 136 + ks * 16 + h8 * 8);
          bf16x8 sv = *(const bf16x8*)(sb + (pt * 32 + r) * 136 + ks * 16 + h8 * 8);
          yo = __builtin_amdgcn_mfma_f32_32x32x16_bf16(cv, sv, yo, 0, 0, 0);
        }
        if (c >= 2) {
          const int pp = pt * 32 + r;
#pragma unroll
          for (int q = 0; q < 16; q++) {
            const int i = it * 32 + (q & 3) + 8 * (q >> 2) + 4 * h8;
            float y = yd[q] + __expf(cum[i]) * yo[q];
            const int pos = scanpos(d, c * 128 + i);
            const size_t idx = (size_t)(b * LT + pos) * 2048 + h * 64 + pp;
            if (d == 0) y += dskip * bf2f(xT[pp * 136 + i]);
            else y += bf2f(Y[idx]);
            Y[idx] = f2bf(y);
          }
        }
      }
      __syncthreads();
      {
        const int pt = wave & 1, nt = wave >> 1;
        const float ecl = __expf(cl);
#pragma unroll
        for (int q = 0; q < 16; q++) sacc[q] *= ecl;
#pragma unroll
        for (int ks = 0; ks < 8; ks++) {
          bf16x8 av = *(const bf16x8*)(xT + (pt * 32 + r) * 136 + ks * 16 + h8 * 8);
          bf16x8 bv = *(const bf16x8*)(BT + (nt * 32 + r) * 136 + ks * 16 + h8 * 8);
          sacc = __builtin_amdgcn_mfma_f32_32x32x16_bf16(av, bv, sacc, 0, 0, 0);
        }
#pragma unroll
        for (int q = 0; q < 16; q++) {
          const int pp = pt * 32 + (q & 3) + 8 * (q >> 2) + 4 * h8;
          sb[pp * 136 + nt * 32 + r] = f2bf(sacc[q]);
        }
      }
    }
  }
}

DI void gate_norm(const int TIDX, const P& p, int bid, int nb) {
  char* big = p.ws + OFF_BIG;
  const bf16_t* Y = (const bf16_t*)(big + B_Y);
  const bf16_t* ZG = (const bf16_t*)(big + B_ZG);
  bf16_t* YN = (bf16_t*)(big + B_YN);
  const int lane = TIDX & 63, wave = TIDX >> 6;
  for (int n = bid * 8 + wave; n < NTOK; n += nb * 8) {
    const int b = n / LT, pos = n - b * LT;
    if (pos < LC) continue;
#pragma unroll
    for (int gq = 0; gq < 4; gq++) {
      const int base = gq * 512 + lane * 8;
      uint4 yv = *(const uint4*)(Y + (size_t)n * 2048 + base);
      uint4 zv = *(const uint4*)(ZG + (size_t)n * 2048 + base);
      float y[8], z[8];
      unpack8(yv, y); unpack8(zv, z);
      float ss = 0.f;
#pragma unroll
      for (int j = 0; j < 8; j++) { y[j] = y[j] * siluf_(z[j]); ss += y[j] * y[j]; }
      ss = wave_sum(ss);
      const float rs = rsqrtf(ss * (1.f / 512.f) + 1e-6f);
#pragma unroll
      for (int j = 0; j < 8; j++) y[j] = y[j] * rs * p.ssd_nw[base + j];
      *(uint4*)(YN + (size_t)n * 2048 + base) = pack8(y);
    }
  }
}

DI void run_phase(const int TIDX, const P& p, int ph, int bid, int nb, char* smem, const bool dry = false) {
  char* ws = p.ws;
  char* big = ws + OFF_BIG;
  float* X = (float*)(ws + OFF_X);
  const float* mod = (const float*)(ws + OFF_MOD);
  bf16_t* H = (bf16_t*)(ws + OFF_H);
  switch (ph) {
    case 0: {
      mod_gemv(TIDX, p, bid, nb, smem);
      tconv(TIDX, p.ev_w_in, 2560, 1024, 2560, (bf16_t*)(ws + OFF_WIN0), 1024, 0, bid, nb, smem);
      tconv(TIDX, p.ev_w_out, 1024, 1024, 1024, (bf16_t*)(ws + OFF_WOUT0), 1536, 0, bid, nb, smem);
      tconv(TIDX, p.ev_w_out + 512 * 1024, 1024, 512, 1024, (bf16_t*)(ws + OFF_WOUT0), 1536, 1024, bid, nb, smem);
      tconv(TIDX, p.ssd_w_in, 5184, 1024, 5184, (bf16_t*)(ws + OFF_WIN1), 1024, 0, bid, nb, smem);
      tconv(TIDX, p.ssd_w_out, 1024, 2048, 1024, (bf16_t*)(ws + OFF_WOUT1), 2048, 0, bid, nb, smem);
      tconv(TIDX, p.pwq, 2048, 1024, 2048, (bf16_t*)(ws + OFF_WQ), 1024, 0, bid, nb, smem);
      tconv(TIDX, p.pwq + 1024 * 2048, 2048, 1024, 2048, (bf16_t*)(ws + OFF_WQ) + 2048 * 1024, 1024, 0, bid, nb, smem);
      tconv(TIDX, p.w2, 512, 64, 512, (bf16_t*)(ws + OFF_W2C), 64, 0, bid, nb, smem);
      tconv(TIDX, p.w2 + 64 * 512, 512, 64, 512, (bf16_t*)(ws + OFF_W2C) + 512 * 64, 64, 0, bid, nb, smem);
      tconv(TIDX, p.a2, 512, 64, 512, (bf16_t*)(ws + OFF_A2C), 64, 0, bid, nb, smem);
      tconv(TIDX, p.a2 + 64 * 512, 512, 64, 512, (bf16_t*)(ws + OFF_A2C) + 512 * 64, 64, 0, bid, nb, smem);
      tconv(TIDX, p.g2, 512, 128, 512, (bf16_t*)(ws + OFF_G2T), 128, 0, bid, nb, smem);
      conv_flat(TIDX, p.pkeys, (bf16_t*)(ws + OFF_KEYS), (size_t)2 * 16 * 128 * 128, bid, nb);
      conv_fp8(TIDX, p.pu, (unsigned char*)(ws + OFF_UB), (float*)(ws + OFF_UB + 16777216), bid, nb);
      conv_fp8(TIDX, p.pv, (unsigned char*)(ws + OFF_VB), (float*)(ws + OFF_VB + 16777216), bid, nb);
    } break;
    case 1: norm_rows(TIDX, p, 0, 0, true, false, bid, nb); break;
    case 2: {
      bf16_t* Z = (bf16_t*)(big + B_Z0);
      auto epi = [=](int m, int n, float v) { Z[(size_t)m * 2560 + n] = f2bf(v); };
      for (int t = bid; t < 72 * 20; t += nb) {
        int mt = t / 20, nt = t % 20;
        gemm_tile(TIDX, H, 1024, (const bf16_t*)(ws + OFF_WIN0), 1024, 1024, mt * 256, nt * 128, epi, smem);
      }
    } break;
    case 3: prep0(TIDX, p, bid, nb); break;
    case 4: {
      float* DEC = (float*)(big + B_DEC);
      bf16_t* AL = (bf16_t*)(big + B_AL);
      bf16_t* G = (bf16_t*)(big + B_G);
      const float* w0 = p.w0; const float* a0 = p.a0;
      auto epi1 = [=](int m, int n, float v) {
        int d = n >> 9, c = n & 511, hh = c >> 6, i = c & 63;
        int b = m / LT, pos = m - b * LT;
        float x = w0[n] + v;
        float w = -softplusf_(-x) - 0.5f;
        DEC[(size_t)d * (NB * 8 * LT * 64) + ((size_t)(b * 8 + hh) * LT + pos) * 64 + i] = expf(-expf(w));
      };
      auto epi2 = [=](int m, int n, float v) {
        int d = n >> 9, c = n & 511, hh = c >> 6, i = c & 63;
        int b = m / LT, pos = m - b * LT;
        AL[(size_t)d * (NB * 8 * LT * 64) + ((size_t)(b * 8 + hh) * LT + pos) * 64 + i] = f2bf(sigmoidf_(a0[n] + v));
      };
      auto epi3 = [=](int m, int n, float v) { G[(size_t)m * 512 + n] = f2bf(v); };
      for (int t = bid; t < 1440; t += nb) {
        if (t < 576) {
          gemm_tile(TIDX, (const bf16_t*)(big + B_AW), 64, (const bf16_t*)(ws + OFF_W2C), 64, 64, (t >> 3) * 256, (t & 7) * 128, epi1, smem);
        } else if (t < 1152) {
          int t2 = t - 576;
          gemm_tile(TIDX, (const bf16_t*)(big + B_AA), 64, (const bf16_t*)(ws + OFF_A2C), 64, 64, (t2 >> 3) * 256, (t2 & 7) * 128, epi2, smem);
        } else {
          int t2 = t - 1152;
          gemm_tile(TIDX, (const bf16_t*)(big + B_AG), 128, (const bf16_t*)(ws + OFF_G2T), 128, 128, (t2 >> 2) * 256, (t2 & 3) * 128, epi3, smem);
        }
      }
    } break;
    case 5: {
      if (nb >= 256) {
        if (bid < 128) wkv_task(TIDX, p, bid, smem);
        else for (int t = bid - 128; t < 576; t += nb - 128) attn_task(TIDX, p, t, smem);
      } else {
        for (int t = bid; t < 128; t += nb) wkv_task(TIDX, p, t, smem);
        for (int t = bid; t < 576; t += nb) attn_task(TIDX, p, t, smem);
      }
    } break;
    case 6: {
      const float* gate = mod;
      const float* xc_ = p.ctx; const float* xl_ = p.x;
      auto epi = [=](int m, int n, float v) {
        int b = m / LT, pos = m - b * LT;
        int rr = pos < LC ? 8 : b;
        const float* xr = pos < LC ? xc_ + ((size_t)(b * LC + pos)) * DM : xl_ + ((size_t)(b * SEQ + pos - LC)) * DM;
        X[(size_t)m * DM + n] = xr[n] + gate[(size_t)rr * 6144 + 2 * 1024 + n] * v;
      };
      for (int t = bid; t < 72 * 8; t += nb)
        gemm_tile(TIDX, (const bf16_t*)(big + B_YMIX), 1536, (const bf16_t*)(ws + OFF_WOUT0), 1536, 1536, (t >> 3) * 256, (t & 7) * 128, epi, smem);
    } break;
    case 7: norm_rows(TIDX, p, 0, 1, false, false, bid, nb); break;
    case 8: {
      bf16_t* QP = (bf16_t*)(big + B_QP);
      auto epi = [=](int m, int n, float v) { QP[(size_t)m * 2048 + n] = f2bf(v); };
      for (int t = bid; t < 72 * 16; t += nb)
        gemm_tile(TIDX, H, 1024, (const bf16_t*)(ws + OFF_WQ), 1024, 1024, (t >> 4) * 256, (t & 15) * 128, epi, smem);
    } break;
    case 9: break;
    case 10:
      for (int t = bid; t < 72 * 8; t += nb) route2_task(TIDX, p, 0, (t >> 3) * 256, t & 7, smem);
      break;
    case 11: peer_gather(TIDX, p, 0, false, bid, nb, dry); break;
    case 12: {
      bf16_t* ZG = (bf16_t*)(big + B_ZG);
      bf16_t* ZX = (bf16_t*)(big + B_ZX);
      float* DT = (float*)(big + B_DT);
      auto epi = [=](int m, int n, float v) {
        if (n < 2048) ZG[(size_t)m * 2048 + n] = f2bf(v);
        else if (n < 5120) ZX[(size_t)m * 3072 + n - 2048] = f2bf(v);
        else if (n < 5184) DT[(size_t)m * 64 + n - 5120] = v;
      };
      for (int t = bid; t < 72 * 41; t += nb) {
        int mt = t / 41, nt = t % 41;
        gemm_tile(TIDX, H, 1024, (const bf16_t*)(ws + OFF_WIN1), 1024, 1024, mt * 256, nt * 128, epi, smem);
      }
    } break;
    case 13: {
      conv_phase(TIDX, p, bid, nb);
      conv_fp8(TIDX, p.pu + (size_t)16384 * 1024, (unsigned char*)(ws + OFF_UB), (float*)(ws + OFF_UB + 16777216), bid, nb);
      conv_fp8(TIDX, p.pv + (size_t)16384 * 1024, (unsigned char*)(ws + OFF_VB), (float*)(ws + OFF_VB + 16777216), bid, nb);
    } break;
    case 14:
      for (int t = bid; t < 256; t += nb) ssd_task(TIDX, p, t, smem);
      break;
    case 15: gate_norm(TIDX, p, bid, nb); break;
    case 16: {
      const float* gate = mod + (size_t)9 * 6144;
      auto epi = [=](int m, int n, float v) {
        int b = m / LT;
        X[(size_t)m * DM + n] += gate[(size_t)b * 6144 + 2 * 1024 + n] * v;
      };
      for (int t = bid; t < 64 * 8; t += nb) {
        int mtl = t >> 3, b = mtl >> 3, mt = b * 9 + 1 + (mtl & 7);
        gemm_tile(TIDX, (const bf16_t*)(big + B_YN), 2048, (const bf16_t*)(ws + OFF_WOUT1), 2048, 2048, mt * 256, (t & 7) * 128, epi, smem);
      }
    } break;
    case 17: norm_rows(TIDX, p, 1, 1, false, true, bid, nb); break;
    case 18: {
      bf16_t* QP = (bf16_t*)(big + B_QP);
      auto epi = [=](int m, int n, float v) { QP[(size_t)m * 2048 + n] = f2bf(v); };
      for (int t = bid; t < 64 * 16; t += nb) {
        int mtl = t >> 4, b = mtl >> 3, mt = b * 9 + 1 + (mtl & 7);
        gemm_tile(TIDX, H, 1024, (const bf16_t*)(ws + OFF_WQ) + 2048 * 1024, 1024, 1024, mt * 256, (t & 15) * 128, epi, smem);
      }
    } break;
    case 19: break;
    case 20:
      for (int t = bid; t < 64 * 8; t += nb) {
        int mtl = t >> 3, b = mtl >> 3, mt = b * 9 + 1 + (mtl & 7);
        route2_task(TIDX, p, 1, mt * 256, t & 7, smem);
      }
      break;
    case 21: peer_gather(TIDX, p, 1, true, bid, nb, false); break;
  }
}
constexpr int NPHASE = 22;
#ifndef DUP_MASK
#define DUP_MASK 0u
#endif

__global__ void __launch_bounds__(NTHR) mega(P p) {
  __shared__ __attribute__((aligned(16))) char smem[SMEM_BYTES];
  cg::grid_group grid = cg::this_grid();
#define PHC(i, last)                                             \
  {                                                              \
    P q = p;                                                     \
    int bid = blockIdx.x, nb = gridDim.x;                        \
    char* sm = smem;                                             \
    int TIDX = __builtin_amdgcn_workitem_id_x();                 \
    asm volatile("" : "+s"(q.ws), "+s"(bid), "+s"(nb), "+v"(TIDX)); \
    if ((DUP_MASK >> i) & 1) { run_phase(TIDX, q, i, bid, nb, sm, true); grid.sync(); } \
    run_phase(TIDX, q, i, bid, nb, sm);                          \
    if (!last) grid.sync();                                      \
  }
  PHC(0, 0) PHC(1, 0) PHC(2, 0) PHC(3, 0) PHC(4, 0) PHC(5, 0) PHC(6, 0) PHC(7, 0) PHC(8, 0) PHC(10, 0)
  PHC(11, 0) PHC(12, 0) PHC(13, 0) PHC(14, 0) PHC(15, 0) PHC(16, 0) PHC(17, 0) PHC(18, 0) PHC(20, 0) PHC(21, 1)
}

extern "C" void kernel_launch(void* const* d_in, const int* in_sizes, int n_in, void* d_out, int out_size, void* d_ws,
                              size_t ws_size, hipStream_t stream) {
  static int grid_blocks = 0;
  if (!grid_blocks) {
    int dev = 0, cus = 0, per_cu = 0;
    hipGetDevice(&dev);
    hipDeviceGetAttribute(&cus, hipDeviceAttributeMultiprocessorCount, dev);
    hipOccupancyMaxActiveBlocksPerMultiprocessor(&per_cu, mega, NTHR, 0);
    if (per_cu < 1) per_cu = 1;
    grid_blocks = cus * per_cu;
  }
  P p;
  memset(&p, 0, sizeof(p));
  const float** fp = (const float**)&p;
  for (int i = 0; i < 35; i++) fp[i] = (const float*)d_in[i];
  p.out = (float*)d_out;
  p.ws = (char*)d_ws;
  if (ws_size < WS_NEED) fprintf(stderr, "workspace too small: %zu < %zu\n", ws_size, (size_t)WS_NEED);
  void* args[] = {&p};
  hipError_t e = hipLaunchCooperativeKernel((void*)mega, dim3(grid_blocks), dim3(NTHR), args, 0, stream);
  if (e != hipSuccess) fprintf(stderr, "cooperative launch failed: %s (grid %d)\n", hipGetErrorString(e), grid_blocks);
}
```

Measured before the change: 4.782 ms.

## Split RWKV scan across head halves, add finalize phase, vectorize GEMM epilogues

The bidirectional RWKV scan is split so each task handles half the value rows of a head with 32-step chunks, packed f32x2 state updates and software-prefetched LDS reads. Group-norm and bonus handling move into a separate finalize phase that sums both directions, which shrinks the mixed output to 1024 columns and lets the output projection GEMM drop its extra K. GEMM epilogues now stage the accumulators through LDS and write 8 contiguous values per thread with vector stores. Faster bf16 conversion, rcp and exp2 intrinsics are also used. The cost is an extra grid-wide sync, an extra intermediate buffer round-trip, and the loss of the old scheduling that ran WKV and attention on disjoint blocks at the same time.

```diff
diff --git a/kernel.hip b/kernel.hip
--- a/kernel.hip
+++ b/kernel.hip
@@ -42,8 +42,10 @@
 constexpr size_t B_AW = B_AL + 37748736;
 constexpr size_t B_AA = B_AW + 2359296;
 constexpr size_t B_AG = B_AA + 2359296;
-constexpr size_t B_YMIX = B_AG + 4718592;
-constexpr size_t B_L0END = B_YMIX + 56623104;
+constexpr size_t B_YMIX = B_AW;
+constexpr size_t B_OUT = B_YMIX + 37748736;
+constexpr size_t B_L0END = B_OUT + 37748736;
+constexpr size_t OFF_BON = OFF_UB + 16777216 + 1048576;
 constexpr size_t B_QP = 0;
 constexpr size_t B_S = 75497472;
 constexpr size_t B_EI = B_S + 150994944;
@@ -70,13 +72,14 @@
   char* ws;
 };
 
-DI bf16_t f2bf(float f) {
-  unsigned u = __float_as_uint(f);
-  u += 0x7fffu + ((u >> 16) & 1u);
-  return (bf16_t)(u >> 16);
-}
+typedef float f32x2 __attribute__((ext_vector_type(2)));
+typedef __bf16 bf16x2_t __attribute__((ext_vector_type(2)));
+DI bf16_t f2bf(float f) { return __builtin_bit_cast(bf16_t, (__bf16)f); }
 DI float bf2f(bf16_t b) { return __uint_as_float(((unsigned)b) << 16); }
-DI unsigned pack2(float a, float b) { return (unsigned)f2bf(a) | ((unsigned)f2bf(b) << 16); }
+DI unsigned pack2(float a, float b) {
+  f32x2 f = {a, b};
+  return __builtin_bit_cast(unsigned, __builtin_convertvector(f, bf16x2_t));
+}
 DI float lo2f(unsigned u) { return __uint_as_float(u << 16); }
 DI float hi2f(unsigned u) { return __uint_as_float(u & 0xffff0000u); }
 DI void unpack8(const uint4& r, float* v) {
@@ -123,7 +126,6 @@
   v += shx_(v, 32, lane);
   return v;
 }
-typedef float f32x2 __attribute__((ext_vector_type(2)));
 DI void cvt16_fp8(const uint4& w, float* f) {
   f32x2 t;
   t = __builtin_amdgcn_cvt_pk_f32_fp8((int)w.x, false); f[0] = t.x; f[1] = t.y;
@@ -135,8 +137,8 @@
   t = __builtin_amdgcn_cvt_pk_f32_fp8((int)w.w, false); f[12] = t.x; f[13] = t.y;
   t = __builtin_amdgcn_cvt_pk_f32_fp8((int)w.w, true); f[14] = t.x; f[15] = t.y;
 }
-DI float sigmoidf_(float x) { return 1.f / (1.f + __expf(-x)); }
-DI float siluf_(float x) { return x / (1.f + __expf(-x)); }
+DI float sigmoidf_(float x) { return __builtin_amdgcn_rcpf(1.f + __expf(-x)); }
+DI float siluf_(float x) { return x * __builtin_amdgcn_rcpf(1.f + __expf(-x)); }
 DI float softplusf_(float y) { return fmaxf(y, 0.f) + log1pf(__expf(-fabsf(y))); }
 DI int scanpos(int d, int pp) { return d ? (pp < LC ? LC - 1 - pp : LT + LC - 1 - pp) : pp; }
 DI int rowmod(int n) { int b = n / LT; int pos = n - b * LT; return pos < LC ? 8 : b; }
@@ -206,16 +208,23 @@
     }
     __syncthreads();
   }
+  float* Cs = (float*)smem;
 #pragma unroll
   for (int mt = 0; mt < 2; mt++)
 #pragma unroll
     for (int nt = 0; nt < 2; nt++)
 #pragma unroll
-      for (int q = 0; q < 16; q++) {
-        int m = m0 + wm * 64 + mt * 32 + (q & 3) + 8 * (q >> 2) + 4 * h8;
-        int n = n0 + wn * 64 + nt * 32 + r;
-        epi(m, n, acc[mt][nt][q]);
-      }
+      for (int q = 0; q < 16; q++)
+        Cs[(wm * 64 + mt * 32 + (q & 3) + 8 * (q >> 2) + 4 * h8) * 132 + wn * 64 + nt * 32 + r] = acc[mt][nt][q];
+  __syncthreads();
+#pragma unroll
+  for (int i = 0; i < 8; i++) {
+    const int seg = i * NTHR + tid;
+    const int row = seg >> 4, cs = (seg & 15) * 8;
+    const float4 c0 = *(const float4*)(Cs + row * 132 + cs), c1 = *(const float4*)(Cs + row * 132 + cs + 4);
+    float v[8] = {c0.x, c0.y, c0.z, c0.w, c1.x, c1.y, c1.z, c1.w};
+    epi(m0 + row, n0 + cs, v);
+  }
 }
 
 DI void tconv(const int TIDX, const float* __restrict__ src, int lds_, int K, int N, bf16_t* __restrict__ dst, int ldd, int koff, int bid,
@@ -456,105 +465,140 @@
   }
 }
 
-DI void wkv_task(const int TIDX, const P& p, int task, char* smem) {
+DI float reduce16(float v) {
+  v += dpp_f(v, 0);
+  v += dpp_f(v, 1);
+  v += dpp_f(v, 2);
+  v += __builtin_bit_cast(float, __builtin_amdgcn_mov_dpp(__builtin_bit_cast(int, v), 0x140, 0xF, 0xF, true));
+  return v;
+}
+DI void reduce16_2(float& a, float& b) {
+  a += dpp_f(a, 0); b += dpp_f(b, 0);
+  a += dpp_f(a, 1); b += dpp_f(b, 1);
+  a += dpp_f(a, 2); b += dpp_f(b, 2);
+  a += __builtin_bit_cast(float, __builtin_amdgcn_mov_dpp(__builtin_bit_cast(int, a), 0x140, 0xF, 0xF, true));
+  b += __builtin_bit_cast(float, __builtin_amdgcn_mov_dpp(__builtin_bit_cast(int, b), 0x140, 0xF, 0xF, true));
+}
+DI void wkv2_task(const int TIDX, const P& p, int task, char* smem) {
   char* big = p.ws + OFF_BIG;
-  const int d = task & 1, h = (task >> 1) & 7, b = task >> 4;
+  const int rh = task & 1, d = (task >> 1) & 1, h = (task >> 2) & 7, b = task >> 5;
   const bf16_t* R = (const bf16_t*)(big + B_R); const bf16_t* KB = (const bf16_t*)(big + B_KB);
   const bf16_t* KK = (const bf16_t*)(big + B_KK); const bf16_t* V = (const bf16_t*)(big + B_V);
   const bf16_t* AL = (const bf16_t*)(big + B_AL) + (size_t)d * NB * 8 * LT * 64;
   const float* DEC = (const float*)(big + B_DEC) + (size_t)d * NB * 8 * LT * 64;
-  const bf16_t* G = (const bf16_t*)(big + B_G);
-  bf16_t* YM = (bf16_t*)(big + B_YMIX);
+  bf16_t* OUT = (bf16_t*)(big + B_OUT) + (size_t)d * NB * 8 * LT * 64;
+  float* BON = (float*)(p.ws + OFF_BON) + (size_t)d * NB * 8 * LT;
   float* bufs = (float*)smem;
-  float* outb = bufs + 2 * 6 * 1024;
-  const int tid = TIDX, lane = tid & 63;
-  const int row = tid >> 3, ks = tid & 7;
-  const int ls = tid >> 5, li = (tid & 31) * 2;
+  float* outb = bufs + 2 * 6 * 2048;
+  const int tid = TIDX;
+  const int row = tid >> 4, ks = tid & 15;
+  const int ls = tid >> 4, li = (tid & 15) * 4;
   const size_t hb = (size_t)(b * 8 + h) * LT;
-  const float ka0 = p.k_a[h * 64 + li], ka1 = p.k_a[h * 64 + li + 1];
-  float S[8];
-#pragma unroll
-  for (int j = 0; j < 8; j++) S[j] = 0.f;
-  float pr[12];
+  const float4 ka = *(const float4*)(p.k_a + h * 64 + li);
+  const float4 rk = *(const float4*)(p.r_k + h * 64 + li);
+  f32x2 S01 = {0.f, 0.f}, S23 = {0.f, 0.f};
+  float pr[24];
   auto gload = [&](int chunk) {
-    const int pos = scanpos(d, chunk * 16 + ls);
+    const int pos = scanpos(d, chunk * 32 + ls);
     const size_t e0 = (hb + pos) * 64 + li;
-    unsigned r2 = *(const unsigned*)(R + e0), k2 = *(const unsigned*)(KB + e0), kk2 = *(const unsigned*)(KK + e0);
-    unsigned v2 = *(const unsigned*)(V + e0), a2 = *(const unsigned*)(AL + e0);
-    float2 dc = *(const float2*)(DEC + e0);
-    float a_0 = lo2f(a2), a_1 = hi2f(a2);
-    pr[0] = lo2f(r2); pr[1] = hi2f(r2);
-    pr[2] = dc.x; pr[3] = dc.y;
-    pr[4] = lo2f(k2) * (1.f + (a_0 - 1.f) * ka0); pr[5] = hi2f(k2) * (1.f + (a_1 - 1.f) * ka1);
-    pr[6] = lo2f(v2); pr[7] = hi2f(v2);
-    pr[8] = -lo2f(kk2); pr[9] = -hi2f(kk2);
-    pr[10] = lo2f(kk2) * a_0; pr[11] = hi2f(kk2) * a_1;
+    const uint2 r4 = *(const uint2*)(R + e0), k4 = *(const uint2*)(KB + e0), kk4 = *(const uint2*)(KK + e0);
+    const uint2 v4 = *(const uint2*)(V + e0), a4 = *(const uint2*)(AL + e0);
+    const float4 dc = *(const float4*)(DEC + e0);
+    const float a0 = lo2f(a4.x), a1 = hi2f(a4.x), a2 = lo2f(a4.y), a3 = hi2f(a4.y);
+    const float q0 = lo2f(kk4.x), q1 = hi2f(kk4.x), q2 = lo2f(kk4.y), q3 = hi2f(kk4.y);
+    pr[0] = lo2f(r4.x); pr[1] = hi2f(r4.x); pr[2] = lo2f(r4.y); pr[3] = hi2f(r4.y);
+    pr[4] = dc.x; pr[5] = dc.y; pr[6] = dc.z; pr[7] = dc.w;
+    pr[8] = lo2f(k4.x) * (1.f + (a0 - 1.f) * ka.x); pr[9] = hi2f(k4.x) * (1.f + (a1 - 1.f) * ka.y);
+    pr[10] = lo2f(k4.y) * (1.f + (a2 - 1.f) * ka.z); pr[11] = hi2f(k4.y) * (1.f + (a3 - 1.f) * ka.w);
+    pr[12] = lo2f(v4.x); pr[13] = hi2f(v4.x); pr[14] = lo2f(v4.y); pr[15] = hi2f(v4.y);
+    pr[16] = -q0; pr[17] = -q1; pr[18] = -q2; pr[19] = -q3;
+    pr[20] = q0 * a0; pr[21] = q1 * a1; pr[22] = q2 * a2; pr[23] = q3 * a3;
+    float bp = pr[0] * pr[8] * rk.x + pr[1] * pr[9] * rk.y + pr[2] * pr[10] * rk.z + pr[3] * pr[11] * rk.w;
+    bp = reduce16(bp);
+    if (rh == 0 && (tid & 15) == 0) BON[hb + pos] = bp;
   };
   auto lstore = [&](int bufi) {
-    float* bb = bufs + bufi * 6 * 1024 + ls * 64 + li;
-#pragma unroll
-    for (int q = 0; q < 6; q++) *(float2*)(bb + q * 1024) = make_float2(pr[2 * q], pr[2 * q + 1]);
+    float* bb = bufs + bufi * 6 * 2048 + ls * 64 + li;
+#pragma unroll
+    for (int q = 0; q < 6; q++) *(float4*)(bb + q * 2048) = make_float4(pr[4 * q], pr[4 * q + 1], pr[4 * q + 2], pr[4 * q + 3]);
   };
   __syncthreads();
   gload(0);
   lstore(0);
   __syncthreads();
-  const int nch = LT / 16;
+  const int nch = LT / 32;
   for (int ch = 0; ch < nch; ch++) {
     const int cur = ch & 1;
     if (ch + 1 < nch) gload(ch + 1);
-    const float* bb = bufs + cur * 6 * 1024;
+    const float* bb = bufs + cur * 6 * 2048;
+    const float* qb = bb + ks * 4;
+    const float* vb = bb + 3 * 2048 + rh * 32 + row;
+    float4 n_kn = *(const float4*)(qb + 4 * 2048), n_dc = *(const float4*)(qb + 1 * 2048), n_bv = *(const float4*)(qb + 5 * 2048);
+    float4 n_kd = *(const float4*)(qb + 2 * 2048), n_rr = *(const float4*)(qb);
+    float n_vv = vb[0];
+    float upend = 0.f;
 #pragma unroll 4
-    for (int s = 0; s < 16; s++) {
-      const float* q0 = bb + s * 64 + ks * 8;
-      float4 kn0 = *(const float4*)(q0 + 4 * 1024), kn1 = *(const float4*)(q0 + 4 * 1024 + 4);
-      float sa = S[0] * kn0.x + S[1] * kn0.y + S[2] * kn0.z + S[3] * kn0.w + S[4] * kn1.x + S[5] * kn1.y + S[6] * kn1.z +
-                 S[7] * kn1.w;
-      sa = reduce8(sa);
-      const float vv = bb[3 * 1024 + s * 64 + row];
-      float4 dc0 = *(const float4*)(q0 + 1 * 1024), dc1 = *(const float4*)(q0 + 1 * 1024 + 4);
-      float4 bb0 = *(const float4*)(q0 + 5 * 1024), bb1 = *(const float4*)(q0 + 5 * 1024 + 4);
-      float4 kd0 = *(const float4*)(q0 + 2 * 1024), kd1 = *(const float4*)(q0 + 2 * 1024 + 4);
-      S[0] = S[0] * dc0.x + sa * bb0.x + vv * kd0.x;
-      S[1] = S[1] * dc0.y + sa * bb0.y + vv * kd0.y;
-      S[2] = S[2] * dc0.z + sa * bb0.z + vv * kd0.z;
-      S[3] = S[3] * dc0.w + sa * bb0.w + vv * kd0.w;
-      S[4] = S[4] * dc1.x + sa * bb1.x + vv * kd1.x;
-      S[5] = S[5] * dc1.y + sa * bb1.y + vv * kd1.y;
-      S[6] = S[6] * dc1.z + sa * bb1.z + vv * kd1.z;
-      S[7] = S[7] * dc1.w + sa * bb1.w + vv * kd1.w;
-      float4 r0 = *(const float4*)(q0), r1 = *(const float4*)(q0 + 4);
-      float o = S[0] * r0.x + S[1] * r0.y + S[2] * r0.z + S[3] * r0.w + S[4] * r1.x + S[5] * r1.y + S[6] * r1.z + S[7] * r1.w;
-      o = reduce8(o);
-      if (ks == 0) outb[s * 64 + row] = o;
-    }
+    for (int s = 0; s < 32; s++) {
+      const float4 kn = n_kn, dc = n_dc, bv = n_bv, kd = n_kd, rr = n_rr;
+      const float vv = n_vv;
+      if (s + 1 < 32) {
+        const float* q1 = qb + (s + 1) * 64;
+        n_kn = *(const float4*)(q1 + 4 * 2048); n_dc = *(const float4*)(q1 + 1 * 2048); n_bv = *(const float4*)(q1 + 5 * 2048);
+        n_kd = *(const float4*)(q1 + 2 * 2048); n_rr = *(const float4*)(q1);
+        n_vv = vb[(s + 1) * 64];
+      }
+      f32x2 t = S01 * (f32x2){kn.x, kn.y};
+      t = S23 * (f32x2){kn.z, kn.w} + t;
+      float sa = t.x + t.y;
+      reduce16_2(sa, upend);
+      if (s > 0) outb[(s - 1) * 32 + row] = upend;
+      const f32x2 sa2 = {sa, sa}, vv2 = {vv, vv};
+      S01 = S01 * (f32x2){dc.x, dc.y} + sa2 * (f32x2){bv.x, bv.y} + vv2 * (f32x2){kd.x, kd.y};
+      S23 = S23 * (f32x2){dc.z, dc.w} + sa2 * (f32x2){bv.z, bv.w} + vv2 * (f32x2){kd.z, kd.w};
+      f32x2 u = S01 * (f32x2){rr.x, rr.y};
+      u = S23 * (f32x2){rr.z, rr.w} + u;
+      upend = u.x + u.y;
+    }
+    upend = reduce16(upend);
+    outb[31 * 32 + row] = upend;
     __syncthreads();
     {
-      const int pos = scanpos(d, ch * 16 + ls);
-      const int n = b * LT + pos;
-      const float o0 = outb[ls * 64 + li], o1 = outb[ls * 64 + li + 1];
-      float sm = o0 + o1;
-#pragma unroll
-      for (int off = 1; off < 32; off <<= 1) sm += SHX(sm, off);
-      const float mean = sm * (1.f / 64.f);
-      const float d0 = o0 - mean, d1 = o1 - mean;
-      float vs = d0 * d0 + d1 * d1;
-#pragma unroll
-      for (int off = 1; off < 32; off <<= 1) vs += SHX(vs, off);
-      const float rstd = rsqrtf(vs * (1.f / 64.f) + 64e-5f);
-      const int c0 = h * 64 + li;
-      float bs = bb[0 * 1024 + ls * 64 + li] * bb[2 * 1024 + ls * 64 + li] * p.r_k[c0] +
-                 bb[0 * 1024 + ls * 64 + li + 1] * bb[2 * 1024 + ls * 64 + li + 1] * p.r_k[c0 + 1];
-#pragma unroll
-      for (int off = 1; off < 32; off <<= 1) bs += SHX(bs, off);
-      const float v0 = bb[3 * 1024 + ls * 64 + li], v1 = bb[3 * 1024 + ls * 64 + li + 1];
-      const unsigned g2 = *(const unsigned*)(G + (size_t)n * 512 + c0);
-      const float y0 = (d0 * rstd * p.gn_w[c0] + p.gn_b[c0] + bs * v0) * lo2f(g2);
-      const float y1 = (d1 * rstd * p.gn_w[c0 + 1] + p.gn_b[c0 + 1] + bs * v1) * hi2f(g2);
-      *(unsigned*)(YM + (size_t)n * 1536 + 512 + d * 512 + c0) = pack2(y0, y1);
+      const int idx = tid * 2, s = idx >> 5, r2 = idx & 31;
+      const int pos = scanpos(d, ch * 32 + s);
+      *(unsigned*)(OUT + (hb + pos) * 64 + rh * 32 + r2) = pack2(outb[idx], outb[idx + 1]);
     }
     if (ch + 1 < nch) lstore(cur ^ 1);
     __syncthreads();
+  }
+}
+DI void wkv_finalize(const int TIDX, const P& p, int bid, int nb) {
+  char* big = p.ws + OFF_BIG;
+  const bf16_t* OUT = (const bf16_t*)(big + B_OUT);
+  const float* BON = (const float*)(p.ws + OFF_BON);
+  const bf16_t* V = (const bf16_t*)(big + B_V);
+  const bf16_t* G = (const bf16_t*)(big + B_G);
+  bf16_t* YM = (bf16_t*)(big + B_YMIX);
+  const int lane = TIDX & 63, wave = TIDX >> 6;
+  for (int item = bid * 8 + wave; item < NTOK * 8; item += nb * 8) {
+    const int n = item >> 3, h = item & 7;
+    const int b = n / LT, pos = n - b * LT;
+    const size_t hb = (size_t)(b * 8 + h) * LT + pos;
+    const int c = h * 64 + lane;
+    const float vval = bf2f(V[hb * 64 + lane]);
+    const float gw = p.gn_w[c], gb = p.gn_b[c];
+    float y = 0.f;
+#pragma unroll
+    for (int d = 0; d < 2; d++) {
+      const float o = bf2f(OUT[((size_t)d * NB * 8 * LT + hb) * 64 + lane]);
+      const float mean = wave_sum_dpp(o, lane) * (1.f / 64.f);
+      const float dd = o - mean;
+      const float var = wave_sum_dpp(dd * dd, lane) * (1.f / 64.f);
+      const float rstd = rsqrtf(var + 64e-5f);
+      const float bon = BON[(size_t)d * NB * 8 * LT + hb];
+      y += dd * rstd * gw + gb + bon * vval;
+    }
+    y *= bf2f(G[(size_t)n * 512 + c]);
+    YM[(size_t)n * 1024 + 512 + c] = f2bf(y);
   }
 }
 
@@ -614,12 +658,12 @@
     for (int q = 0; q < 16; q++) mx = fmaxf(mx, s1[q]);
     mx = fmaxf(mx, SHX(mx, 32));
     const float mnew = fmaxf(m, mx);
-    const float alpha = exp2f(m - mnew);
+    const float alpha = __builtin_amdgcn_exp2f(m - mnew);
     float sum = 0.f;
 #pragma unroll
-    for (int q = 0; q < 16; q++) { s0[q] = exp2f(s0[q] - mnew); sum += s0[q]; }
-#pragma unroll
-    for (int q = 0; q < 16; q++) { s1[q] = exp2f(s1[q] - mnew); sum += s1[q]; }
+    for (int q = 0; q < 16; q++) { s0[q] = __builtin_amdgcn_exp2f(s0[q] - mnew); sum += s0[q]; }
+#pragma unroll
+    for (int q = 0; q < 16; q++) { s1[q] = __builtin_amdgcn_exp2f(s1[q] - mnew); sum += s1[q]; }
     l = l * alpha + sum;
     m = mnew;
 #pragma unroll
@@ -653,7 +697,7 @@
   }
   l += SHX(l, 32);
   const float inv = 1.f / l;
-  bf16_t* orow = YM + (size_t)(b * LT + q0 + r) * 1536 + head * 64;
+  bf16_t* orow = YM + (size_t)(b * LT + q0 + r) * 1024 + head * 64;
 #pragma unroll
   for (int g4 = 0; g4 < 4; g4++) {
     uint2 w0, w1;
@@ -1172,8 +1216,7 @@
     case 0: {
       mod_gemv(TIDX, p, bid, nb, smem);
       tconv(TIDX, p.ev_w_in, 2560, 1024, 2560, (bf16_t*)(ws + OFF_WIN0), 1024, 0, bid, nb, smem);
-      tconv(TIDX, p.ev_w_out, 1024, 1024, 1024, (bf16_t*)(ws + OFF_WOUT0), 1536, 0, bid, nb, smem);
-      tconv(TIDX, p.ev_w_out + 512 * 1024, 1024, 512, 1024, (bf16_t*)(ws + OFF_WOUT0), 1536, 1024, bid, nb, smem);
+      tconv(TIDX, p.ev_w_out, 1024, 1024, 1024, (bf16_t*)(ws + OFF_WOUT0), 1024, 0, bid, nb, smem);
       tconv(TIDX, p.ssd_w_in, 5184, 1024, 5184, (bf16_t*)(ws + OFF_WIN1), 1024, 0, bid, nb, smem);
       tconv(TIDX, p.ssd_w_out, 1024, 2048, 1024, (bf16_t*)(ws + OFF_WOUT1), 2048, 0, bid, nb, smem);
       tconv(TIDX, p.pwq, 2048, 1024, 2048, (bf16_t*)(ws + OFF_WQ), 1024, 0, bid, nb, smem);
@@ -1190,7 +1233,7 @@
     case 1: norm_rows(TIDX, p, 0, 0, true, false, bid, nb); break;
     case 2: {
       bf16_t* Z = (bf16_t*)(big + B_Z0);
-      auto epi = [=](int m, int n, float v) { Z[(size_t)m * 2560 + n] = f2bf(v); };
+      auto epi = [=](int m, int n, const float* v) { *(uint4*)(Z + (size_t)m * 2560 + n) = pack8(v); };
       for (int t = bid; t < 72 * 20; t += nb) {
         int mt = t / 20, nt = t % 20;
         gemm_tile(TIDX, H, 1024, (const bf16_t*)(ws + OFF_WIN0), 1024, 1024, mt * 256, nt * 128, epi, smem);
@@ -1202,19 +1245,29 @@
       bf16_t* AL = (bf16_t*)(big + B_AL);
       bf16_t* G = (bf16_t*)(big + B_G);
       const float* w0 = p.w0; const float* a0 = p.a0;
-      auto epi1 = [=](int m, int n, float v) {
+      auto epi1 = [=](int m, int n, const float* v) {
         int d = n >> 9, c = n & 511, hh = c >> 6, i = c & 63;
         int b = m / LT, pos = m - b * LT;
-        float x = w0[n] + v;
-        float w = -softplusf_(-x) - 0.5f;
-        DEC[(size_t)d * (NB * 8 * LT * 64) + ((size_t)(b * 8 + hh) * LT + pos) * 64 + i] = expf(-expf(w));
+        float o[8];
+#pragma unroll
+        for (int j = 0; j < 8; j++) {
+          float x = w0[n + j] + v[j];
+          float w = -softplusf_(-x) - 0.5f;
+          o[j] = __expf(-__expf(w));
+        }
+        float* dp = DEC + (size_t)d * (NB * 8 * LT * 64) + ((size_t)(b * 8 + hh) * LT + pos) * 64 + i;
+        *(float4*)dp = make_float4(o[0], o[1], o[2], o[3]);
+        *(float4*)(dp + 4) = make_float4(o[4], o[5], o[6], o[7]);
       };
-      auto epi2 = [=](int m, int n, float v) {
+      auto epi2 = [=](int m, int n, const float* v) {
         int d = n >> 9, c = n & 511, hh = c >> 6, i = c & 63;
         int b = m / LT, pos = m - b * LT;
-        AL[(size_t)d * (NB * 8 * LT * 64) + ((size_t)(b * 8 + hh) * LT + pos) * 64 + i] = f2bf(sigmoidf_(a0[n] + v));
+        float o[8];
+#pragma unroll
+        for (int j = 0; j < 8; j++) o[j] = sigmoidf_(a0[n + j] + v[j]);
+        *(uint4*)(AL + (size_t)d * (NB * 8 * LT * 64) + ((size_t)(b * 8 + hh) * LT + pos) * 64 + i) = pack8(o);
       };
-      auto epi3 = [=](int m, int n, float v) { G[(size_t)m * 512 + n] = f2bf(v); };
+      auto epi3 = [=](int m, int n, const float* v) { *(uint4*)(G + (size_t)m * 512 + n) = pack8(v); };
       for (int t = bid; t < 1440; t += nb) {
         if (t < 576) {
           gemm_tile(TIDX, (const bf16_t*)(big + B_AW), 64, (const bf16_t*)(ws + OFF_W2C), 64, 64, (t >> 3) * 256, (t & 7) * 128, epi1, smem);
@@ -1228,30 +1281,32 @@
       }
     } break;
     case 5: {
-      if (nb >= 256) {
-        if (bid < 128) wkv_task(TIDX, p, bid, smem);
-        else for (int t = bid - 128; t < 576; t += nb - 128) attn_task(TIDX, p, t, smem);
-      } else {
-        for (int t = bid; t < 128; t += nb) wkv_task(TIDX, p, t, smem);
-        for (int t = bid; t < 576; t += nb) attn_task(TIDX, p, t, smem);
-      }
+      for (int t = bid; t < 256; t += nb) wkv2_task(TIDX, p, t, smem);
+      for (int t = bid; t < 576; t += nb) attn_task(TIDX, p, t, smem);
     } break;
+    case 22: wkv_finalize(TIDX, p, bid, nb); break;
+    case 23: for (int t = bid; t < 256; t += nb) wkv2_task(TIDX, p, t, smem); break;
+    case 24: for (int t = bid; t < 576; t += nb) attn_task(TIDX, p, t, smem); break;
     case 6: {
       const float* gate = mod;
       const float* xc_ = p.ctx; const float* xl_ = p.x;
-      auto epi = [=](int m, int n, float v) {
+      auto epi = [=](int m, int n, const float* v) {
         int b = m / LT, pos = m - b * LT;
         int rr = pos < LC ? 8 : b;
-        const float* xr = pos < LC ? xc_ + ((size_t)(b * LC + pos)) * DM : xl_ + ((size_t)(b * SEQ + pos - LC)) * DM;
-        X[(size_t)m * DM + n] = xr[n] + gate[(size_t)rr * 6144 + 2 * 1024 + n] * v;
+        const float* xr = (pos < LC ? xc_ + ((size_t)(b * LC + pos)) * DM : xl_ + ((size_t)(b * SEQ + pos - LC)) * DM) + n;
+        const float* gp = gate + (size_t)rr * 6144 + 2 * 1024 + n;
+        const float4 x0 = *(const float4*)xr, x1 = *(const float4*)(xr + 4), g0 = *(const float4*)gp, g1 = *(const float4*)(gp + 4);
+        float* xo = X + (size_t)m * DM + n;
+        *(float4*)xo = make_float4(x0.x + g0.x * v[0], x0.y + g0.y * v[1], x0.z + g0.z * v[2], x0.w + g0.w * v[3]);
+        *(float4*)(xo + 4) = make_float4(x1.x + g1.x * v[4], x1.y + g1.y * v[5], x1.z + g1.z * v[6], x1.w + g1.w * v[7]);
       };
       for (int t = bid; t < 72 * 8; t += nb)
-        gemm_tile(TIDX, (const bf16_t*)(big + B_YMIX), 1536, (const bf16_t*)(ws + OFF_WOUT0), 1536, 1536, (t >> 3) * 256, (t & 7) * 128, epi, smem);
+        gemm_tile(TIDX, (const bf16_t*)(big + B_YMIX), 1024, (const bf16_t*)(ws + OFF_WOUT0), 1024, 1024, (t >> 3) * 256, (t & 7) * 128, epi, smem);
     } break;
     case 7: norm_rows(TIDX, p, 0, 1, false, false, bid, nb); break;
     case 8: {
       bf16_t* QP = (bf16_t*)(big + B_QP);
-      auto epi = [=](int m, int n, float v) { QP[(size_t)m * 2048 + n] = f2bf(v); };
+      auto epi = [=](int m, int n, const float* v) { *(uint4*)(QP + (size_t)m * 2048 + n) = pack8(v); };
       for (int t = bid; t < 72 * 16; t += nb)
         gemm_tile(TIDX, H, 1024, (const bf16_t*)(ws + OFF_WQ), 1024, 1024, (t >> 4) * 256, (t & 15) * 128, epi, smem);
     } break;
@@ -1264,10 +1319,14 @@
       bf16_t* ZG = (bf16_t*)(big + B_ZG);
       bf16_t* ZX = (bf16_t*)(big + B_ZX);
       float* DT = (float*)(big + B_DT);
-      auto epi = [=](int m, int n, float v) {
-        if (n < 2048) ZG[(size_t)m * 2048 + n] = f2bf(v);
-        else if (n < 5120) ZX[(size_t)m * 3072 + n - 2048] = f2bf(v);
-        else if (n < 5184) DT[(size_t)m * 64 + n - 5120] = v;
+      auto epi = [=](int m, int n, const float* v) {
+        if (n < 2048) *(uint4*)(ZG + (size_t)m * 2048 + n) = pack8(v);
+        else if (n < 5120) *(uint4*)(ZX + (size_t)m * 3072 + n - 2048) = pack8(v);
+        else if (n < 5184) {
+          float* dp = DT + (size_t)m * 64 + n - 5120;
+          *(float4*)dp = make_float4(v[0], v[1], v[2], v[3]);
+          *(float4*)(dp + 4) = make_float4(v[4], v[5], v[6], v[7]);
+        }
       };
       for (int t = bid; t < 72 * 41; t += nb) {
         int mt = t / 41, nt = t % 41;
@@ -1285,9 +1344,14 @@
     case 15: gate_norm(TIDX, p, bid, nb); break;
     case 16: {
       const float* gate = mod + (size_t)9 * 6144;
-      auto epi = [=](int m, int n, float v) {
+      auto epi = [=](int m, int n, const float* v) {
         int b = m / LT;
-        X[(size_t)m * DM + n] += gate[(size_t)b * 6144 + 2 * 1024 + n] * v;
+        const float* gp = gate + (size_t)b * 6144 + 2 * 1024 + n;
+        const float4 g0 = *(const float4*)gp, g1 = *(const float4*)(gp + 4);
+        float* xo = X + (size_t)m * DM + n;
+        const float4 x0 = *(const float4*)xo, x1 = *(const float4*)(xo + 4);
+        *(float4*)xo = make_float4(x0.x + g0.x * v[0], x0.y + g0.y * v[1], x0.z + g0.z * v[2], x0.w + g0.w * v[3]);
+        *(float4*)(xo + 4) = make_float4(x1.x + g1.x * v[4], x1.y + g1.y * v[5], x1.z + g1.z * v[6], x1.w + g1.w * v[7]);
       };
       for (int t = bid; t < 64 * 8; t += nb) {
         int mtl = t >> 3, b = mtl >> 3, mt = b * 9 + 1 + (mtl & 7);
@@ -1297,7 +1361,7 @@
     case 17: norm_rows(TIDX, p, 1, 1, false, true, bid, nb); break;
     case 18: {
       bf16_t* QP = (bf16_t*)(big + B_QP);
-      auto epi = [=](int m, int n, float v) { QP[(size_t)m * 2048 + n] = f2bf(v); };
+      auto epi = [=](int m, int n, const float* v) { *(uint4*)(QP + (size_t)m * 2048 + n) = pack8(v); };
       for (int t = bid; t < 64 * 16; t += nb) {
         int mtl = t >> 4, b = mtl >> 3, mt = b * 9 + 1 + (mtl & 7);
         gemm_tile(TIDX, H, 1024, (const bf16_t*)(ws + OFF_WQ) + 2048 * 1024, 1024, 1024, mt * 256, (t & 15) * 128, epi, smem);
@@ -1314,6 +1378,9 @@
   }
 }
 constexpr int NPHASE = 22;
+#ifndef EXTRA
+#define EXTRA
+#endif
 #ifndef DUP_MASK
 #define DUP_MASK 0u
 #endif
@@ -1332,7 +1399,7 @@
     run_phase(TIDX, q, i, bid, nb, sm);                          \
     if (!last) grid.sync();                                      \
   }
-  PHC(0, 0) PHC(1, 0) PHC(2, 0) PHC(3, 0) PHC(4, 0) PHC(5, 0) PHC(6, 0) PHC(7, 0) PHC(8, 0) PHC(10, 0)
+  PHC(0, 0) PHC(1, 0) PHC(2, 0) PHC(3, 0) PHC(4, 0) PHC(5, 0) EXTRA PHC(22, 0) PHC(6, 0) PHC(7, 0) PHC(8, 0) PHC(10, 0)
   PHC(11, 0) PHC(12, 0) PHC(13, 0) PHC(14, 0) PHC(15, 0) PHC(16, 0) PHC(17, 0) PHC(18, 0) PHC(20, 0) PHC(21, 1)
 }
 
```

Measured after the change: 4.326 ms. 9.5% less time.
